# Performance work log

Hardware: AMD Instinct MI355X
Metric: run time of the kernel (lower is better)

Reference implementation:

```python
"""Hybrid autoregressive decoder trunk: one inference step for a prompt group and a sample group that share the same weights.

Layer i (i = 0..DEPTH-1) applies token mixer (i mod 2): 0 = short gated convolution, 1 = dilated sliding-window attention. Every layer is followed by a gated ConvFFN. Pre-RMSNorm is used before every sub-layer.

Inputs
  x_prompt        (BATCH, SEQ, D_MODEL)          positions 0..SEQ-1
  x_sample        (DEC_BATCH, DEC_SEQ, D_MODEL)  positions PAST_LEN..PAST_LEN+DEC_SEQ-1
  state_sc_conv   (N_CONV_LAYERS, DEC_BATCH, 2, D_MODEL)  last 2 conv-input rows
  cache_kv_d1     (N_ATTN_LAYERS, DEC_BATCH, min(128, PAST_LEN), 2, H_SLOT, HEAD_DIM)
  cache_kv_d4     (N_ATTN_LAYERS, DEC_BATCH, min(512, PAST_LEN), 2, H_SLOT, HEAD_DIM)
  cache_kv_d16    (N_ATTN_LAYERS, DEC_BATCH, min(2048, PAST_LEN), 2, H_SLOT, HEAD_DIM)
  state_ffn_conv  (DEPTH, DEC_BATCH, 2, D_FF)    last 2 up-projected gate rows
  followed by the weights.

Output tuple
  (y_prompt (BATCH, SEQ, D_MODEL),
   y_sample (DEC_BATCH, DEC_SEQ, D_MODEL),
   prompt_sc_conv  (N_CONV_LAYERS, BATCH, 2, D_MODEL),
   prompt_kv_d1    (N_ATTN_LAYERS, BATCH, min(128, SEQ), 2, H_SLOT, HEAD_DIM),
   prompt_kv_d4    (N_ATTN_LAYERS, BATCH, min(512, SEQ), 2, H_SLOT, HEAD_DIM),
   prompt_kv_d16   (N_ATTN_LAYERS, BATCH, min(2048, SEQ), 2, H_SLOT, HEAD_DIM),
   prompt_ffn_conv (DEPTH, BATCH, 2, D_FF),
   sample_sc_conv  (N_CONV_LAYERS, DEC_BATCH, 2, D_MODEL),
   sample_kv_d1, sample_kv_d4, sample_kv_d16  (same layout as the cache inputs),
   sample_ffn_conv (DEPTH, DEC_BATCH, 2, D_FF))
"""
import math
import jax, jax.numpy as jnp
from jax import lax
import numpy as np

D_MODEL = 1024
BATCH = 4
SEQ = 4096
DEPTH = 4
DEC_BATCH = 32
DEC_SEQ = 1
PAST_LEN = 8192

N_MIXERS = 2
N_CONV_LAYERS = (DEPTH + 1) // 2
N_ATTN_LAYERS = DEPTH // 2
SC_WIDTH = 3
GROUPS = ((128, 1), (512, 4), (2048, 16))
N_GROUPS = len(GROUPS)
H_SLOT = 8
HEAD_DIM = 64
ATTN_WIDTH = H_SLOT * HEAD_DIM
QKV_WIDTH = N_GROUPS * 3 * ATTN_WIDTH
N_BUCKETS = 32
MAX_DISTANCE = 2048
QB = 128
D_FF = 2816
FFN_CONV_WIDTH = 3
EPS = 1e-6
SCALE = HEAD_DIM ** -0.5
NEG = -1e30


def rmsnorm(x, g):
    xf = x.astype(jnp.float32)
    r = lax.rsqrt(jnp.mean(xf * xf, axis=-1, keepdims=True) + EPS)
    return (xf * r).astype(x.dtype) * g


def causal_dwconv(u, hist, w):
    width = w.shape[0]
    t = u.shape[1]
    uh = jnp.concatenate([hist.astype(u.dtype), u], axis=1)
    out = w[0] * uh[:, 0:t]
    for j in range(1, width):
        out = out + w[j] * uh[:, j:j + t]
    return out, uh[:, uh.shape[1] - (width - 1):]


def shortconv_mixer(h, hist, w_in, conv_w, w_out):
    bg, cg, xv = jnp.split(h @ w_in, 3, axis=-1)
    conv, new_hist = causal_dwconv(cg * xv, hist, conv_w)
    return (bg * conv) @ w_out, new_hist


def convffn(h, hist, w_gate, w_up, conv_w, conv_b, w_down):
    gconv, new_hist = causal_dwconv(h @ w_gate, hist, conv_w)
    return (jax.nn.silu(gconv + conv_b) * (h @ w_up)) @ w_down, new_hist


def project_qkv(h, w_qkv, q_norm, k_norm):
    b, t, _ = h.shape
    p = (h @ w_qkv).reshape(b, t, N_GROUPS, 3, H_SLOT, HEAD_DIM)
    q = rmsnorm(p[:, :, :, 0], q_norm)
    k = rmsnorm(p[:, :, :, 1], k_norm)
    v = p[:, :, :, 2]
    return q, k, v


def _t5_bucket(dist):
    exact = N_BUCKETS // 2
    n = np.asarray(dist, dtype=np.float32)
    large = exact + np.log(np.maximum(n, 1.0) / exact) / math.log(MAX_DISTANCE / exact) * (N_BUCKETS - exact)
    large = np.minimum(np.floor(large), N_BUCKETS - 1)
    return np.where(n < exact, n, large).astype(np.int32)


def _group_biases(rel_bias):
    out = []
    for g, (win, dil) in enumerate(GROUPS):
        bucket = _t5_bucket(dil * np.arange(win // dil + 1))
        out.append(jnp.take(rel_bias, bucket, axis=0)[:, g * H_SLOT:(g + 1) * H_SLOT].T)
    return out


def dilated_branch(q, span_k, span_v, idx, valid, bias):
    idx_c = np.maximum(idx, 0).astype(np.int32)
    kg = jnp.take(span_k, idx_c, axis=1)
    vg = jnp.take(span_v, idx_c, axis=1)
    logits = jnp.einsum('bqhd,bqkhd->bqhk', q, kg, preferred_element_type=jnp.float32) * SCALE
    logits = logits + bias.astype(jnp.float32)[None, None]
    logits = jnp.where(valid[None, :, None, :], logits, NEG)
    m = jnp.max(logits, axis=-1, keepdims=True)
    e = jnp.exp(logits - m)
    s = jnp.sum(e, axis=-1, keepdims=True)
    out = jnp.einsum('bqhk,bqkhd->bqhd', (e / s).astype(span_v.dtype), vg)
    lse = (m + jnp.log(s))[..., 0]
    return out, lse


def merge_groups(outs, lses):
    w = jax.nn.softmax(jnp.stack(lses, axis=0), axis=0)
    out = w[0][..., None].astype(outs[0].dtype) * outs[0]
    for g in range(1, len(outs)):
        out = out + w[g][..., None].astype(outs[g].dtype) * outs[g]
    return out


def dilated_attention_prompt(q, k, v, biases):
    b, t = q.shape[0], q.shape[1]
    pads = []
    for g, (win, dil) in enumerate(GROUPS):
        pw = ((0, 0), (win, 0), (0, 0), (0, 0))
        pads.append((jnp.pad(k[:, :, g], pw), jnp.pad(v[:, :, g], pw)))
    qi = np.arange(QB, dtype=np.int32)[:, None]

    def block(t0):
        qb = lax.dynamic_slice_in_dim(q, t0, QB, axis=1)
        outs, lses = [], []
        for g, (win, dil) in enumerate(GROUPS):
            back = dil * np.arange(win // dil + 1, dtype=np.int32)[None, :]
            span_k = lax.dynamic_slice_in_dim(pads[g][0], t0, win + QB, axis=1)
            span_v = lax.dynamic_slice_in_dim(pads[g][1], t0, win + QB, axis=1)
            valid = (t0 + jnp.asarray(qi - back, dtype=jnp.int32)) >= 0
            o, l = dilated_branch(qb[:, :, g], span_k, span_v, qi + win - back, valid, biases[g])
            outs.append(o)
            lses.append(l)
        return merge_groups(outs, lses)

    out = lax.map(block, jnp.arange(t // QB, dtype=jnp.int32) * QB)
    out = jnp.moveaxis(out, 0, 1).reshape(b, t, ATTN_WIDTH)
    new_cache = []
    for g, (win, dil) in enumerate(GROUPS):
        keep = min(win, t)
        new_cache.append(jnp.stack([k[:, t - keep:, g], v[:, t - keep:, g]], axis=2))
    return out, new_cache


def dilated_attention_sample(q, k, v, caches, biases):
    b, s = q.shape[0], q.shape[1]
    qi = np.arange(s, dtype=np.int32)[:, None]
    outs, lses, new_cache = [], [], []
    for g, (win, dil) in enumerate(GROUPS):
        cache = caches[g]
        keep = cache.shape[1]
        back = dil * np.arange(win // dil + 1, dtype=np.int32)[None, :]
        span_k = jnp.concatenate([cache[:, :, 0], k[:, :, g]], axis=1)
        span_v = jnp.concatenate([cache[:, :, 1], v[:, :, g]], axis=1)
        idx = keep + qi - back
        o, l = dilated_branch(q[:, :, g], span_k, span_v, idx, jnp.asarray(idx >= 0), biases[g])
        outs.append(o)
        lses.append(l)
        n = span_k.shape[1]
        new_cache.append(jnp.stack([span_k[:, n - keep:], span_v[:, n - keep:]], axis=2))
    return merge_groups(outs, lses).reshape(b, s, ATTN_WIDTH), new_cache


def setup_inputs(seed: int = 0) -> dict:
    key = jax.random.key(seed)
    ks = jax.random.split(key, 24)

    def nrm(k, shape, scale):
        return scale * jax.random.normal(k, shape, jnp.float32)

    buf = [min(win, PAST_LEN) for win, _ in GROUPS]
    return {
        'x_prompt': nrm(ks[0], (BATCH, SEQ, D_MODEL), 1.0),
        'x_sample': nrm(ks[1], (DEC_BATCH, DEC_SEQ, D_MODEL), 1.0),
        'state_sc_conv': nrm(ks[2], (N_CONV_LAYERS, DEC_BATCH, SC_WIDTH - 1, D_MODEL), 1.0),
        'cache_kv_d1': nrm(ks[3], (N_ATTN_LAYERS, DEC_BATCH, buf[0], 2, H_SLOT, HEAD_DIM), 1.0),
        'cache_kv_d4': nrm(ks[4], (N_ATTN_LAYERS, DEC_BATCH, buf[1], 2, H_SLOT, HEAD_DIM), 1.0),
        'cache_kv_d16': nrm(ks[5], (N_ATTN_LAYERS, DEC_BATCH, buf[2], 2, H_SLOT, HEAD_DIM), 1.0),
        'state_ffn_conv': nrm(ks[6], (DEPTH, DEC_BATCH, FFN_CONV_WIDTH - 1, D_FF), 1.0),
        'norm_mix': 1.0 + nrm(ks[7], (DEPTH, D_MODEL), 0.02),
        'norm_ffn': 1.0 + nrm(ks[8], (DEPTH, D_MODEL), 0.02),
        'sc_w_in': nrm(ks[9], (N_CONV_LAYERS, D_MODEL, 3 * D_MODEL), D_MODEL ** -0.5),
        'sc_conv_w': nrm(ks[10], (N_CONV_LAYERS, SC_WIDTH, D_MODEL), SC_WIDTH ** -0.5),
        'sc_w_out': nrm(ks[11], (N_CONV_LAYERS, D_MODEL, D_MODEL), D_MODEL ** -0.5),
        'attn_w_qkv': nrm(ks[12], (N_ATTN_LAYERS, D_MODEL, QKV_WIDTH), D_MODEL ** -0.5),
        'attn_q_norm': 1.0 + nrm(ks[13], (N_ATTN_LAYERS, HEAD_DIM), 0.02),
        'attn_k_norm': 1.0 + nrm(ks[14], (N_ATTN_LAYERS, HEAD_DIM), 0.02),
        'attn_w_out': nrm(ks[15], (N_ATTN_LAYERS, ATTN_WIDTH, D_MODEL), ATTN_WIDTH ** -0.5),
        'rel_bias': nrm(ks[16], (N_BUCKETS, N_GROUPS * H_SLOT), 0.5),
        'ffn_w_gate': nrm(ks[17], (DEPTH, D_MODEL, D_FF), D_MODEL ** -0.5),
        'ffn_w_up': nrm(ks[18], (DEPTH, D_MODEL, D_FF), D_MODEL ** -0.5),
        'ffn_conv_w': nrm(ks[19], (DEPTH, FFN_CONV_WIDTH, D_FF), FFN_CONV_WIDTH ** -0.5),
        'ffn_conv_b': nrm(ks[20], (DEPTH, D_FF), 0.02),
        'ffn_w_down': nrm(ks[21], (DEPTH, D_FF, D_MODEL), D_FF ** -0.5),
    }


def reference(x_prompt, x_sample, state_sc_conv, cache_kv_d1, cache_kv_d4, cache_kv_d16, state_ffn_conv,
              norm_mix, norm_ffn, sc_w_in, sc_conv_w, sc_w_out, attn_w_qkv, attn_q_norm, attn_k_norm,
              attn_w_out, rel_bias, ffn_w_gate, ffn_w_up, ffn_conv_w, ffn_conv_b, ffn_w_down):
    biases = _group_biases(rel_bias)
    xp, xs = x_prompt, x_sample
    bp = xp.shape[0]
    sample_caches = (cache_kv_d1, cache_kv_d4, cache_kv_d16)
    p_sc, s_sc, p_ffn, s_ffn = [], [], [], []
    p_kv = [[] for _ in range(N_GROUPS)]
    s_kv = [[] for _ in range(N_GROUPS)]
    for i in range(DEPTH):
        j = i // N_MIXERS
        hp = rmsnorm(xp, norm_mix[i])
        hs = rmsnorm(xs, norm_mix[i])
        if i % N_MIXERS == 0:
            zero = jnp.zeros((bp, SC_WIDTH - 1, D_MODEL), xp.dtype)
            mp, hist_p = shortconv_mixer(hp, zero, sc_w_in[j], sc_conv_w[j], sc_w_out[j])
            ms, hist_s = shortconv_mixer(hs, state_sc_conv[j], sc_w_in[j], sc_conv_w[j], sc_w_out[j])
            p_sc.append(hist_p)
            s_sc.append(hist_s)
        else:
            qp, kp, vp = project_qkv(hp, attn_w_qkv[j], attn_q_norm[j], attn_k_norm[j])
            op, cp = dilated_attention_prompt(qp, kp, vp, biases)
            qs, ks_, vs = project_qkv(hs, attn_w_qkv[j], attn_q_norm[j], attn_k_norm[j])
            os_, cs = dilated_attention_sample(qs, ks_, vs, [c[j] for c in sample_caches], biases)
            mp = op @ attn_w_out[j]
            ms = os_ @ attn_w_out[j]
            for g in range(N_GROUPS):
                p_kv[g].append(cp[g])
                s_kv[g].append(cs[g])
        xp = xp + mp
        xs = xs + ms
        hp = rmsnorm(xp, norm_ffn[i])
        hs = rmsnorm(xs, norm_ffn[i])
        zero_f = jnp.zeros((bp, FFN_CONV_WIDTH - 1, D_FF), xp.dtype)
        fp, fh_p = convffn(hp, zero_f, ffn_w_gate[i], ffn_w_up[i], ffn_conv_w[i], ffn_conv_b[i], ffn_w_down[i])
        fs, fh_s = convffn(hs, state_ffn_conv[i], ffn_w_gate[i], ffn_w_up[i], ffn_conv_w[i], ffn_conv_b[i], ffn_w_down[i])
        p_ffn.append(fh_p)
        s_ffn.append(fh_s)
        xp = xp + fp
        xs = xs + fs
    return (xp, xs,
            jnp.stack(p_sc, axis=0), jnp.stack(p_kv[0], axis=0), jnp.stack(p_kv[1], axis=0),
            jnp.stack(p_kv[2], axis=0), jnp.stack(p_ffn, axis=0),
            jnp.stack(s_sc, axis=0), jnp.stack(s_kv[0], axis=0), jnp.stack(s_kv[1], axis=0),
            jnp.stack(s_kv[2], axis=0), jnp.stack(s_ffn, axis=0))
```

## Files before the change

kernel.hip:

```cpp
#include <hip/hip_runtime.h>
#include <hip/hip_cooperative_groups.h>
#include <cstdio>
#include <cstdint>
#include <cmath>
namespace cg = cooperative_groups;
namespace pg8 {
#define PG8_LAS __attribute__((address_space(3)))
typedef unsigned short bf16_t;
typedef short bf16x8 __attribute__((ext_vector_type(8)));
typedef float f32x4 __attribute__((ext_vector_type(4)));
typedef unsigned u32x4 __attribute__((ext_vector_type(4)));
constexpr int BM = 256, BK = 64, HALF = 128, HTB = HALF * BK * 2  , STAGE_BYTES = 8 * HTB, NXCD = 8, WGM = 8;

__host__ __device__ __forceinline__ int lds_byte(int r, int c) { const int st = (r >> 4) * 2 + (c >> 5), rr = r & 15, cc = c & 31, ob = rr * 64 + cc * 2; return st * 1024 + (ob ^ (((ob >> 9) & 1) << 5)); }
__host__ __device__ __forceinline__ void stage_rc(int b, int& R, int& C) { const int st = b / 1024, sb = b % 1024, swz = sb ^ (((sb >> 9) & 1) << 5); R = (st >> 1) * 16 + swz / 64; C = (st & 1) * 32 + (swz % 64) / 2; }
__host__ __device__ __forceinline__ int perm32(int rho) { const int n = rho >> 4, i = rho & 15; return 8 * (i >> 2) + 4 * n + (i & 3); }

struct Unit { int pm, pn; };
struct Gemm { const bf16_t* A; const bf16_t* Bt; int M, N, K; };

struct StaticOrder {
    int nM, nN, nwg, G, c;
    __host__ __device__ __forceinline__ void init(int M, int N, int G_, int c_) { nM = M / BM; nN = N / BM; nwg = nM * nN; G = G_; c = c_; }
    __host__ __device__ __forceinline__ bool next(int i, Unit& u) const {
        const long L = (long)i * G + c; if (L >= nwg) return false;
        int wgid = (int)L; { const int q = nwg / NXCD, r = nwg % NXCD, xcd = wgid % NXCD, off = wgid / NXCD; wgid = (xcd < r ? xcd * (q + 1) : r * (q + 1) + (xcd - r) * q) + off; }
        const int nig = WGM * nN, gid = wgid / nig, fm = gid * WGM, gsz = (nM - fm) < WGM ? (nM - fm) : WGM;
        u.pm = fm + ((wgid % nig) % gsz); u.pn = (wgid % nig) / gsz; return true;
    }
    __device__ __forceinline__ void a_ready(const Unit&) const {}
    __device__ __forceinline__ void done(const Unit&) const {}
};

__device__ __forceinline__ unsigned cvt_pk_bf16(float lo, float hi) { unsigned r; asm volatile("v_cvt_pk_bf16_f32 %0, %1, %2" : "=v"(r) : "v"(lo), "v"(hi)); return r; }

template <class Epi, class Sched, bool ALIGN_EPI = false, bool SP2 = false>
__device__ __forceinline__ void gemm_phase(PG8_LAS unsigned char* lds, const Gemm g, const Sched& S, const Epi& E, int tid_in) {
    int tid_ = tid_in; asm volatile("" : "+v"(tid_));
    const int tid = tid_, wid = __builtin_amdgcn_readfirstlane(tid >> 6), lane = tid & 63, wr = wid >> 2, wc = wid & 3, fr = lane & 15, fq = lane >> 4;
    const int K = g.K, nt = K / BK;
    unsigned voffA[2], voffB[2];
#pragma unroll
    for (int i = 0; i < 2; ++i) { int R, C; stage_rc(tid * 16 + i * 8192, R, C); const int Rb = Epi::PERM ? ((R & ~31) + perm32(R & 31)) : R;
        const int Ra = Epi::APERM ? (64 * (R >> 6) + 4 * (R & 15) + ((R >> 4) & 3)) : R;
        voffA[i] = (unsigned)(Ra * K + C) * 2u; voffB[i] = (unsigned)(Rb * K + C) * 2u; }
    const size_t kstep = (size_t)(BK * 2);
    const size_t hstep = (size_t)HALF * K * 2;
    const size_t tstep = 2 * hstep;
    const unsigned ldsw = (unsigned)wid * 1024u;
    const int aoff = lds_byte(wr * 64 + fr, fq * 8), boff = lds_byte(wc * 32 + fr, fq * 8);
#define PG8_SA(b, h) (((b) * 2 + (h)) * HTB)
#define PG8_SB(b, h) ((4 + (b) * 2 + (h)) * HTB)
#define PG8_STAGE(bufoff, gbase, voff) do { _Pragma("unroll") for (int _i = 0; _i < 2; ++_i) \
        __builtin_amdgcn_global_load_lds((const unsigned*)((const char*)(gbase) + (voff)[_i]), (PG8_LAS unsigned*)(lds + (bufoff) + ldsw + _i * 8192), 16, 0, 0); } while (0)
#define PG8_LDA(dst, b, h) do { _Pragma("unroll") for (int m = 0; m < 4; ++m) _Pragma("unroll") for (int k = 0; k < 2; ++k) dst[m][k] = *(const PG8_LAS bf16x8*)(lds + PG8_SA(b, h) + aoff + m * 2048 + k * 1024); } while (0)
#define PG8_LDB(dst, b, h) do { _Pragma("unroll") for (int n = 0; n < 2; ++n) _Pragma("unroll") for (int k = 0; k < 2; ++k) dst[n][k] = *(const PG8_LAS bf16x8*)(lds + PG8_SB(b, h) + boff + n * 2048 + k * 1024); } while (0)
#define PG8_MMA(ai, bj, At, Bt) do { __builtin_amdgcn_s_setprio(1); _Pragma("unroll") for (int m = 0; m < 4; ++m) _Pragma("unroll") for (int n = 0; n < 2; ++n) _Pragma("unroll") for (int k = 0; k < 2; ++k) \
        acc[ai][bj][m][n] = __builtin_amdgcn_mfma_f32_16x16x32_bf16(Bt[n][k], At[m][k], acc[ai][bj][m][n], 0, 0, 0); __builtin_amdgcn_s_setprio(0); } while (0)
#define PG8_WAIT_V(n) asm volatile("s_waitcnt vmcnt(" #n ")" ::: "memory")
#define PG8_WAIT_L(n) asm volatile("s_waitcnt lgkmcnt(" #n ")" ::: "memory")
#define PG8_BAR __builtin_amdgcn_s_barrier()
#define PG8_SCHED __builtin_amdgcn_sched_barrier(0)
    Unit cur, nxt; int ui = 0;
    if (!S.next(0, cur)) return;
    f32x4 acc[2][2][4][2];
#pragma unroll
    for (int a = 0; a < 2; ++a)
#pragma unroll
        for (int b = 0; b < 2; ++b)
#pragma unroll
            for (int m = 0; m < 4; ++m)
#pragma unroll
                for (int n = 0; n < 2; ++n) acc[a][b][m][n] = (f32x4){0.f, 0.f, 0.f, 0.f};
    bf16x8 At[4][2], B0[2][2], B1[2][2];
    const char* cA = (const char*)g.A + (size_t)cur.pm * tstep; const char* cB = (const char*)g.Bt + (size_t)cur.pn * tstep;
    S.a_ready(cur);
    if constexpr (SP2) {
        PG8_STAGE(PG8_SB(0, 0), cB, voffB); PG8_STAGE(PG8_SB(0, 1), cB + hstep, voffB); PG8_STAGE(PG8_SA(0, 0), cA, voffA); PG8_STAGE(PG8_SA(0, 1), cA + hstep, voffA);
        if (wr == 1) PG8_BAR;
        PG8_WAIT_V(2); PG8_BAR;
        PG8_STAGE(PG8_SB(1, 0), cB + kstep, voffB); PG8_STAGE(PG8_SA(1, 0), cA + kstep, voffA); PG8_STAGE(PG8_SB(1, 1), cB + hstep + kstep, voffB);
        PG8_WAIT_V(6); PG8_BAR;
    } else {
        PG8_STAGE(PG8_SB(0, 0), cB, voffB); PG8_STAGE(PG8_SA(0, 0), cA, voffA); PG8_STAGE(PG8_SB(0, 1), cB + hstep, voffB); PG8_STAGE(PG8_SA(0, 1), cA + hstep, voffA);
        if (wr == 1) PG8_BAR;
        PG8_WAIT_V(4); PG8_BAR;
        PG8_STAGE(PG8_SB(1, 0), cB + kstep, voffB); PG8_STAGE(PG8_SA(1, 0), cA + kstep, voffA); PG8_STAGE(PG8_SB(1, 1), cB + hstep + kstep, voffB);
        PG8_WAIT_V(6); PG8_BAR;
    }
    for (;;) {
        const bool has_next = S.next(ui + 1, nxt);
        const char* nA = has_next ? (const char*)g.A + (size_t)nxt.pm * tstep : cA; const char* nB = has_next ? (const char*)g.Bt + (size_t)nxt.pn * tstep : cB;
        for (int t = 0; t < nt; t += 2) {
            const bool last = (t == nt - 2);
            const char* a1 = cA + (size_t)(t + 1) * kstep;
            const char* a2 = last ? nA : cA + (size_t)(t + 2) * kstep; const char* b2 = last ? nB : cB + (size_t)(t + 2) * kstep;
            const char* a3 = a2 + kstep; const char* b3 = b2 + kstep;
            if (last && has_next) S.a_ready(nxt);
            if constexpr (SP2) {
            PG8_LDB(B0, 0, 0); PG8_LDB(B1, 0, 1); PG8_SCHED; PG8_LDA(At, 0, 0); PG8_STAGE(PG8_SA(1, 1), a1 + hstep, voffA);
            PG8_WAIT_V(8); PG8_WAIT_L(0); PG8_BAR; PG8_MMA(0, 0, At, B0); PG8_MMA(0, 1, At, B1); PG8_BAR; PG8_SCHED;
            PG8_LDA(At, 0, 1); PG8_STAGE(PG8_SB(0, 0), b2, voffB); PG8_STAGE(PG8_SB(0, 1), b2 + hstep, voffB); PG8_STAGE(PG8_SA(0, 0), a2, voffA);
            PG8_WAIT_V(8); PG8_WAIT_L(0); PG8_BAR; PG8_MMA(1, 0, At, B0); PG8_MMA(1, 1, At, B1); PG8_BAR; PG8_SCHED;
            PG8_LDB(B0, 1, 0); PG8_LDB(B1, 1, 1); PG8_SCHED; PG8_LDA(At, 1, 0); PG8_STAGE(PG8_SA(0, 1), a2 + hstep, voffA);
            PG8_WAIT_V(8); PG8_WAIT_L(0); PG8_BAR; PG8_MMA(0, 0, At, B0); PG8_MMA(0, 1, At, B1); PG8_BAR; PG8_SCHED;
            PG8_LDA(At, 1, 1); PG8_STAGE(PG8_SB(1, 0), b3, voffB); PG8_STAGE(PG8_SB(1, 1), b3 + hstep, voffB); PG8_STAGE(PG8_SA(1, 0), a3, voffA);
            PG8_WAIT_V(8); PG8_WAIT_L(0); PG8_BAR; PG8_MMA(1, 0, At, B0); PG8_MMA(1, 1, At, B1); PG8_BAR; PG8_SCHED;
            } else {
            PG8_LDB(B0, 0, 0); PG8_SCHED; PG8_LDA(At, 0, 0); PG8_STAGE(PG8_SA(1, 1), a1 + hstep, voffA);
            PG8_WAIT_L(8); PG8_BAR; PG8_WAIT_L(0); PG8_MMA(0, 0, At, B0); PG8_BAR; PG8_SCHED;
            PG8_LDB(B1, 0, 1); PG8_STAGE(PG8_SB(0, 0), b2, voffB);
            PG8_BAR; PG8_WAIT_L(0); PG8_MMA(0, 1, At, B1); PG8_BAR;
            PG8_LDA(At, 0, 1); PG8_STAGE(PG8_SA(0, 0), a2, voffA);
            PG8_BAR; PG8_WAIT_L(0); PG8_MMA(1, 0, At, B0); PG8_BAR; PG8_SCHED;
            PG8_STAGE(PG8_SB(0, 1), b2 + hstep, voffB);
            PG8_WAIT_V(6); PG8_BAR; PG8_MMA(1, 1, At, B1); PG8_BAR;
            PG8_LDB(B0, 1, 0); PG8_SCHED; PG8_LDA(At, 1, 0); PG8_STAGE(PG8_SA(0, 1), a2 + hstep, voffA);
            PG8_WAIT_L(8); PG8_BAR; PG8_WAIT_L(0); PG8_MMA(0, 0, At, B0); PG8_BAR; PG8_SCHED;
            PG8_LDB(B1, 1, 1); PG8_STAGE(PG8_SB(1, 0), b3, voffB);
            PG8_BAR; PG8_WAIT_L(0); PG8_MMA(0, 1, At, B1); PG8_BAR;
            PG8_LDA(At, 1, 1); PG8_STAGE(PG8_SA(1, 0), a3, voffA);
            PG8_BAR; PG8_WAIT_L(0); PG8_MMA(1, 0, At, B0); PG8_BAR; PG8_SCHED;
            PG8_STAGE(PG8_SB(1, 1), b3 + hstep, voffB);
            PG8_WAIT_V(6); PG8_BAR; PG8_MMA(1, 1, At, B1); PG8_BAR;
            }
        }
        if constexpr (ALIGN_EPI) { if (wr == 0) PG8_BAR; }
        if constexpr (!Epi::AFTER_DRAIN) { E(acc, cur, wr, wc, fr, fq, ui); S.done(cur); }
        if (!has_next) break;
#pragma unroll
        for (int a = 0; a < 2; ++a)
#pragma unroll
            for (int b = 0; b < 2; ++b)
#pragma unroll
                for (int m = 0; m < 4; ++m)
#pragma unroll
                    for (int n = 0; n < 2; ++n) acc[a][b][m][n] = (f32x4){0.f, 0.f, 0.f, 0.f};
        cur = nxt; cA = nA; cB = nB; ++ui;
        if constexpr (ALIGN_EPI) { if (wr == 1) PG8_BAR; }
    }
    PG8_WAIT_V(0);
    if constexpr (!ALIGN_EPI) { if (wr == 0) PG8_BAR; }
    PG8_BAR;
    if constexpr (Epi::AFTER_DRAIN) { E.fused(acc, cur, wr, wc, fr, fq, lds, wid, lane); S.done(cur); }
#undef PG8_SA
#undef PG8_SB
#undef PG8_STAGE
#undef PG8_LDA
#undef PG8_LDB
#undef PG8_MMA
#undef PG8_WAIT_V
#undef PG8_WAIT_L
#undef PG8_BAR
#undef PG8_SCHED
}
}

constexpr int DM = 1024, NBATCH = 4, SEQ = 4096, M = NBATCH * SEQ, DEPTH = 4, SB = 32, DFF = 2816, NH = 8, HD = 64, AW = 512, QKVW = 4608;
constexpr int NWAVES = 8, NTHR = 512;
constexpr float EPS = 1e-6f, NEGF = -1e30f;

constexpr size_t O_YP = 0;
constexpr size_t O_YS = O_YP + (size_t)M * DM;
constexpr size_t O_PSC = O_YS + (size_t)SB * DM;
constexpr size_t O_PK1 = O_PSC + 2ull * NBATCH * 2 * DM;
constexpr size_t O_PK4 = O_PK1 + 2ull * NBATCH * 128 * 1024;
constexpr size_t O_PK16 = O_PK4 + 2ull * NBATCH * 512 * 1024;
constexpr size_t O_PFFN = O_PK16 + 2ull * NBATCH * 2048 * 1024;
constexpr size_t O_SSC = O_PFFN + 4ull * NBATCH * 2 * DFF;
constexpr size_t O_SK1 = O_SSC + 2ull * SB * 2 * DM;
constexpr size_t O_SK4 = O_SK1 + 2ull * SB * 128 * 1024;
constexpr size_t O_SK16 = O_SK4 + 2ull * SB * 512 * 1024;
constexpr size_t O_SFFN = O_SK16 + 2ull * SB * 2048 * 1024;
constexpr size_t O_END = O_SFFN + 4ull * SB * 2 * DFF;
static_assert(O_END == 215949312ull, "output size");

constexpr size_t MiB = 1u << 20;
constexpr size_t WS_CTL = 0;
constexpr size_t WS_INTAB = 28672;
constexpr size_t WS_WIN = 1 * MiB;
constexpr size_t WS_WOUT = WS_WIN + 2ull * 3072 * 1024 * 2;
constexpr size_t WS_WQKV = WS_WOUT + 2ull * 1024 * 1024 * 2;
constexpr size_t WS_WAO = WS_WQKV + 2ull * 4608 * 1024 * 2;
constexpr size_t WS_WGU = WS_WAO + 2ull * 1024 * 512 * 2;
constexpr size_t WS_WDN = WS_WGU + 4ull * 5632 * 1024 * 2;
constexpr size_t WS_HN = WS_WDN + 4ull * 1024 * 2816 * 2;
constexpr size_t WS_ZB = WS_HN + (size_t)M * DM * 2;
constexpr size_t WS_BGB = WS_ZB + (size_t)M * DM * 2;
constexpr size_t WS_UB = WS_BGB + (size_t)M * DM * 2;
constexpr size_t WS_GB = WS_UB + (size_t)M * DM * 2;
constexpr size_t WS_UPB = WS_GB + (size_t)M * DFF * 2;
constexpr size_t WS_ACT = WS_UPB + (size_t)M * DFF * 2;
constexpr size_t WS_QP = WS_ACT + (size_t)M * DFF * 2;
constexpr size_t WS_KP = WS_QP + 3ull * M * AW * 2;
constexpr size_t WS_VP = WS_KP + 3ull * M * AW * 2;
constexpr size_t WS_OUTG = WS_VP + 3ull * M * AW * 2;
constexpr size_t WS_LSE = WS_OUTG + 3ull * M * AW * 2;
constexpr size_t WS_OB = WS_LSE + 3ull * M * 8 * 4;
constexpr size_t WS_XSA = WS_OB + (size_t)M * AW * 2;
constexpr size_t WS_XSB = WS_XSA + (size_t)SB * DM * 4;
constexpr size_t WS_RAWA = WS_XSB + (size_t)SB * DM * 4;
constexpr size_t WS_RAWO = WS_RAWA + (size_t)SB * QKVW * 4;
constexpr size_t WS_RAWGU = WS_RAWO + (size_t)SB * DM * 4;
constexpr size_t WS_RAWDN = WS_RAWGU + (size_t)SB * 2 * DFF * 4;
constexpr size_t WS_OS = WS_RAWDN + (size_t)SB * DM * 4;
constexpr size_t WS_ASM = WS_OS + (size_t)SB * AW * 4;
constexpr size_t WS_ASG = WS_ASM + (size_t)SB * DM * 2;
constexpr size_t WS_ADN = WS_ASG + (size_t)SB * DM * 2;
constexpr size_t WS_ZC = WS_ADN + (size_t)SB * DFF * 2;
constexpr size_t WS_BGS = WS_ZC + (size_t)SB * DM * 4;
constexpr size_t WS_SSS = WS_BGS + (size_t)SB * DM * 4;
constexpr size_t WS_SSP = WS_SSS + 8ull * SB * 8;
constexpr size_t WS_GH = WS_SSP + 8ull * M * 8;
constexpr size_t WS_PRE = WS_GH + 64ull * 2 * DFF * 4;
constexpr size_t WS_UH = WS_PRE + 64ull * 2 * DFF * 4;
constexpr size_t WS_BIAS = WS_UH + 64ull * 2 * DFF * 4;
constexpr size_t WS_END = WS_BIAS + 3ull * 8 * 160 * 4;
static_assert(WS_WIN % 256 == 0 && WS_HN % 256 == 0 && WS_QP % 256 == 0 && WS_XSA % 256 == 0 && WS_OS % 256 == 0, "alignment");

constexpr int LDS_BYTES = 147456;
constexpr int LDS_CTL_OFF = 131072;
constexpr int LDS_HALO_OFF = 131072 + 512;
constexpr int LDS_RTAB_OFF = LDS_HALO_OFF + 4096;

#define LAS __attribute__((address_space(3)))
typedef unsigned short bf16;
typedef float f32x4 __attribute__((ext_vector_type(4)));
typedef float f32x16 __attribute__((ext_vector_type(16)));
typedef short bf16x8 __attribute__((ext_vector_type(8)));
typedef short s16x4 __attribute__((ext_vector_type(4)));
typedef unsigned u32x4 __attribute__((ext_vector_type(4)));
typedef unsigned u32x2 __attribute__((ext_vector_type(2)));
typedef short v4i16_t __attribute__((ext_vector_type(4)));

__device__ __forceinline__ unsigned cvtpk(float lo, float hi) { return pg8::cvt_pk_bf16(lo, hi); }
__device__ __forceinline__ float bflo(unsigned w) { return __uint_as_float(w << 16); }
__device__ __forceinline__ float bfhi(unsigned w) { return __uint_as_float(w & 0xffff0000u); }
template <int MASK> __device__ __forceinline__ float sx(float v) { return __int_as_float(__builtin_amdgcn_ds_swizzle(__float_as_int(v), (MASK << 10) | 0x1f)); }
__device__ __forceinline__ float add32(float v) { const auto r = __builtin_amdgcn_permlane32_swap(__float_as_uint(v), __float_as_uint(v), false, false); return __uint_as_float(r[0]) + __uint_as_float(r[1]); }
__device__ __forceinline__ float max32(float v) { const auto r = __builtin_amdgcn_permlane32_swap(__float_as_uint(v), __float_as_uint(v), false, false); return fmaxf(__uint_as_float(r[0]), __uint_as_float(r[1])); }
__device__ __forceinline__ float wave_sum(float v) { v += sx<1>(v); v += sx<2>(v); v += sx<4>(v); v += sx<8>(v); v += sx<16>(v); return add32(v); }
__device__ __forceinline__ float wave_max(float v) { v = fmaxf(v, sx<1>(v)); v = fmaxf(v, sx<2>(v)); v = fmaxf(v, sx<4>(v)); v = fmaxf(v, sx<8>(v)); v = fmaxf(v, sx<16>(v)); return max32(v); }
__device__ __forceinline__ float silu_f(float x) { return x / (1.0f + __expf(-x)); }
__device__ __forceinline__ float silu_fast(float x) { return x * __builtin_amdgcn_rcpf(1.0f + __expf(-x)); }
__device__ __forceinline__ int t5_bucket(int dist) {
    if (dist < 16) return dist;
    double large = 16.0 + log((double)dist / 16.0) / log(128.0) * 16.0;
    int b = (int)floor(large);
    return b > 31 ? 31 : b;
}

struct Ctx {
    LAS unsigned char* lds; int tid, lane, wave, G, bid;
    const float* const* in;
    float* out; unsigned char* ws;
};

struct TItem { const float* W; int K, N; bf16* WT; int drow, k0, n0; const float* gamma; };
__device__ __forceinline__ void transpose_issue(const TItem& t, int lane, f32x4 (&v)[8]) {
#pragma unroll
    for (int i = 0; i < 8; ++i) { const int kk = (lane >> 3) + 8 * i; v[i] = __builtin_nontemporal_load((const f32x4*)(t.W + (size_t)(t.k0 + kk) * t.N + t.n0 + 4 * (lane & 7))); }
}
__device__ __forceinline__ void transpose_finish(const TItem& t, int lane, const f32x4 (&v)[8], LAS float* scr) {
#pragma unroll
    for (int i = 0; i < 8; ++i) { const int kk = (lane >> 3) + 8 * i; f32x4 w = v[i]; if (t.gamma) w *= t.gamma[t.k0 + kk];
        LAS float* d = scr + kk * 33 + 4 * (lane & 7); d[0] = w[0]; d[1] = w[1]; d[2] = w[2]; d[3] = w[3]; }
    asm volatile("s_waitcnt lgkmcnt(0)" ::: "memory");
    const int c = lane & 7;
#pragma unroll
    for (int j = 0; j < 4; ++j) { const int n = (lane >> 3) + 8 * j; const LAS float* s = scr + (8 * c) * 33 + n;
        u32x4 o; o.x = cvtpk(s[0 * 33], s[1 * 33]); o.y = cvtpk(s[2 * 33], s[3 * 33]); o.z = cvtpk(s[4 * 33], s[5 * 33]); o.w = cvtpk(s[6 * 33], s[7 * 33]);
        *(u32x4*)(t.WT + (size_t)(t.drow + n) * t.K + t.k0 + 8 * c) = o; }
    asm volatile("s_waitcnt lgkmcnt(0)" ::: "memory");
}
__host__ __device__ __forceinline__ int drow_in(int n0) {
    if (n0 < 1024) return 2048 + n0;
    if (n0 < 2048) { const int c = n0 - 1024; return 256 * (c >> 7) + (c & 127); }
    const int c = n0 - 2048; return 256 * (c >> 7) + 128 + (c & 127);
}
__host__ __device__ __forceinline__ int drow_qkv(int n0) {
    const int tile = n0 >> 8, hh = (n0 & 255) >> 6, dd = n0 & 63;
    return 256 * tile + 128 * (dd >> 5) + 32 * hh + (dd & 31);
}
__host__ __device__ __forceinline__ int drow_gu(int n0, int up) { return 256 * (n0 >> 7) + 128 * up + (n0 & 127); }

template <int KEEP> __device__ __forceinline__ void shift_copy_range(const float* src, float* dst, long lo, long hi, int tid) {
    constexpr unsigned PER = (unsigned)(KEEP - 1) * 256u;
    constexpr int UNR = 8;
    for (long i0 = lo + tid; i0 < hi; i0 += UNR * NTHR) { f32x4 v[UNR]; unsigned e[UNR];
#pragma unroll
        for (int q = 0; q < UNR; ++q) { const long i = i0 + q * NTHR; const unsigned ii = (unsigned)(i < hi ? i : hi - 1), seg = ii / PER, off = ii % PER;
            e[q] = seg * (unsigned)(KEEP * 256) + off; v[q] = __builtin_nontemporal_load((const f32x4*)src + 256 + e[q]); }
#pragma unroll
        for (int q = 0; q < UNR; ++q) if (i0 + q * NTHR < hi) __builtin_nontemporal_store(v[q], (f32x4*)dst + e[q]); }
}
constexpr long CP_T1 = 64l * 127 * 256, CP_T4 = 64l * 511 * 256, CP_T16 = 64l * 2047 * 256, CP_TOT = CP_T1 + CP_T4 + CP_T16;
constexpr long CP_CH = 16384;
constexpr int CP_NCH = (int)((CP_TOT + CP_CH - 1) / CP_CH);
constexpr int CW_SGU = 4224;
constexpr int CW_CPNEXT = 3584, CW_DONE = 3648;
__device__ __forceinline__ void copy_chunk(const Ctx& F, int c) {
    const long lo = (long)c * CP_CH, hi = lo + CP_CH < CP_TOT ? lo + CP_CH : CP_TOT;
    { const long l = lo, h = hi < CP_T1 ? hi : CP_T1; if (l < h) shift_copy_range<128>(F.in[3], F.out + O_SK1, l, h, F.tid); }
    { const long l = (lo > CP_T1 ? lo : CP_T1) - CP_T1, h = (hi < CP_T1 + CP_T4 ? hi : CP_T1 + CP_T4) - CP_T1; if (l < h) shift_copy_range<512>(F.in[4], F.out + O_SK4, l, h, F.tid); }
    { const long l = (lo > CP_T1 + CP_T4 ? lo : CP_T1 + CP_T4) - (CP_T1 + CP_T4), h = hi - (CP_T1 + CP_T4); if (l < h) shift_copy_range<2048>(F.in[5], F.out + O_SK16, l, h, F.tid); }
}
__device__ __forceinline__ void copy_while(const Ctx& F, int phase_slot, unsigned ngemm) {
    unsigned* ctl = (unsigned*)F.ws; LAS int* tk = (LAS int*)(F.lds + LDS_CTL_OFF + 64);
    for (;;) {
        __syncthreads();
        if (F.tid == 0) { int c = -1;
            const unsigned d = ngemm == ~0u ? 0u : __hip_atomic_load(ctl + CW_DONE + 64 * phase_slot, __ATOMIC_RELAXED, __HIP_MEMORY_SCOPE_AGENT);
            if (d < ngemm) { c = (int)__hip_atomic_fetch_add(ctl + CW_CPNEXT, 1u, __ATOMIC_RELAXED, __HIP_MEMORY_SCOPE_AGENT); if (c >= CP_NCH) c = -1; }
            *tk = c; }
        __syncthreads();
        const int c = *tk; if (c < 0) break;
        copy_chunk(F, c);
    }
}
__device__ __forceinline__ void gemm_done(const Ctx& F, int phase_slot) {
    __syncthreads(); if (F.tid == 0) __hip_atomic_fetch_add((unsigned*)F.ws + CW_DONE + 64 * phase_slot, 1u, __ATOMIC_RELAXED, __HIP_MEMORY_SCOPE_AGENT);
}

typedef unsigned long long u64;
__device__ __forceinline__ u64 ss_fix(float ss) { return (u64)(ss * 4294967296.0f); }
__device__ __forceinline__ void norm_row(const float* xrow, const float* gamma, bf16* orow, unsigned long long* ss, int lane) {
    const f32x4* xr = (const f32x4*)xrow + lane; (void)gamma;
    f32x4 v[4]; float s = 0.f;
#pragma unroll
    for (int j = 0; j < 4; ++j) { v[j] = xr[64 * j]; s += (v[j].x * v[j].x + v[j].y * v[j].y) + (v[j].z * v[j].z + v[j].w * v[j].w); }
    s = wave_sum(s); if (lane == 0) *ss = ss_fix(s);
    u32x2* o8 = (u32x2*)orow + lane;
#pragma unroll
    for (int j = 0; j < 4; ++j) { u32x2 w; w.x = cvtpk(v[j].x, v[j].y); w.y = cvtpk(v[j].z, v[j].w); o8[64 * j] = w; }
}
__device__ __forceinline__ float rs_of(const u64* p) { const float ss = (float)(*p) * 2.3283064365386963e-10f; return 1.0f / sqrtf(ss * (1.0f / DM) + EPS); }
__device__ __forceinline__ void prologue_phase(const Ctx& F) {
    LAS float* scr = (LAS float*)(F.lds + F.wave * 16384);
    const int gw = F.bid * NWAVES + F.wave, NGW = F.G * NWAVES;
    constexpr int I_IN = 16 * 96, I_OUT = 16 * 32, I_QKV = 16 * 144, I_AO = 8 * 32, I_G = 16 * 88, I_DN = 44 * 32;
    constexpr int T_IN = 2 * I_IN, T_OUT = 2 * I_OUT, T_QKV = 2 * I_QKV, T_AO = 2 * I_AO, T_G = 4 * I_G, T_DN = 4 * I_DN;
    constexpr int NITEMS = T_IN + T_OUT + T_QKV + T_AO + 2 * T_G + T_DN;
    auto decode = [&](int it) -> TItem { TItem t; int r = it; t.gamma = nullptr;
        if (r < T_IN) { const int l = r / I_IN, q = r % I_IN, kb = q / 96, nb = q % 96; t.W = F.in[9] + (size_t)l * 1024 * 3072; t.K = 1024; t.N = 3072; t.WT = (bf16*)(F.ws + WS_WIN) + (size_t)l * 3072 * 1024; t.drow = drow_in(32 * nb); t.k0 = 64 * kb; t.n0 = 32 * nb; t.gamma = F.in[7] + (size_t)(2 * l) * DM; return t; } r -= T_IN;
        if (r < T_OUT) { const int l = r / I_OUT, q = r % I_OUT, kb = q / 32, nb = q % 32; t.W = F.in[11] + (size_t)l * 1024 * 1024; t.K = 1024; t.N = 1024; t.WT = (bf16*)(F.ws + WS_WOUT) + (size_t)l * 1024 * 1024; t.drow = 32 * nb; t.k0 = 64 * kb; t.n0 = 32 * nb; return t; } r -= T_OUT;
        if (r < T_QKV) { const int l = r / I_QKV, q = r % I_QKV, kb = q / 144, nb = q % 144; t.W = F.in[12] + (size_t)l * 1024 * 4608; t.K = 1024; t.N = 4608; t.WT = (bf16*)(F.ws + WS_WQKV) + (size_t)l * 4608 * 1024; t.drow = drow_qkv(32 * nb); t.k0 = 64 * kb; t.n0 = 32 * nb; t.gamma = F.in[7] + (size_t)(2 * l + 1) * DM; return t; } r -= T_QKV;
        if (r < T_AO) { const int l = r / I_AO, q = r % I_AO, kb = q / 32, nb = q % 32; t.W = F.in[15] + (size_t)l * 512 * 1024; t.K = 512; t.N = 1024; t.WT = (bf16*)(F.ws + WS_WAO) + (size_t)l * 1024 * 512; t.drow = 32 * nb; t.k0 = 64 * kb; t.n0 = 32 * nb; return t; } r -= T_AO;
        if (r < 2 * T_G) { const int up = r >= T_G ? 1 : 0; r -= up * T_G; const int l = r / I_G, q = r % I_G, kb = q / 88, nb = q % 88; t.W = F.in[17 + up] + (size_t)l * 1024 * 2816; t.K = 1024; t.N = 2816; t.WT = (bf16*)(F.ws + WS_WGU) + (size_t)l * 5632 * 1024; t.drow = drow_gu(32 * nb, up); t.k0 = 64 * kb; t.n0 = 32 * nb; t.gamma = F.in[8] + (size_t)l * DM; return t; } r -= 2 * T_G;
        { const int l = r / I_DN, q = r % I_DN, kb = q / 32, nb = q % 32; t.W = F.in[21] + (size_t)l * 2816 * 1024; t.K = 2816; t.N = 1024; t.WT = (bf16*)(F.ws + WS_WDN) + (size_t)l * 1024 * 2816; t.drow = 32 * nb; t.k0 = 64 * kb; t.n0 = 32 * nb; return t; } };
    if (gw < NITEMS) { TItem cur = decode(gw); f32x4 va[8]; transpose_issue(cur, F.lane, va);
        for (int it = gw; it < NITEMS; it += NGW) { const bool more = it + NGW < NITEMS; TItem nxt = cur; f32x4 vb[8];
            if (more) { nxt = decode(it + NGW); transpose_issue(nxt, F.lane, vb); }
            transpose_finish(cur, F.lane, va, scr);
            if (more) { cur = nxt;
#pragma unroll
                for (int q = 0; q < 8; ++q) va[q] = vb[q]; } } }
    { f32x4 va[4], vb[4];
      if (gw < M) {
#pragma unroll
          for (int q = 0; q < 4; ++q) va[q] = __builtin_nontemporal_load((const f32x4*)(F.in[0] + (size_t)gw * DM) + F.lane + 64 * q);
          for (int m = gw; m < M; m += NGW) { const bool more = m + NGW < M;
              if (more) {
#pragma unroll
                  for (int q = 0; q < 4; ++q) vb[q] = __builtin_nontemporal_load((const f32x4*)(F.in[0] + (size_t)(m + NGW) * DM) + F.lane + 64 * q); }
              float sacc = 0.f;
#pragma unroll
              for (int q = 0; q < 4; ++q) sacc += (va[q].x * va[q].x + va[q].y * va[q].y) + (va[q].z * va[q].z + va[q].w * va[q].w);
              sacc = wave_sum(sacc); if (F.lane == 0) ((unsigned long long*)(F.ws + WS_SSP))[m] = ss_fix(sacc);
              u32x2* o8 = (u32x2*)((bf16*)(F.ws + WS_HN) + (size_t)m * DM) + F.lane;
#pragma unroll
              for (int q = 0; q < 4; ++q) { u32x2 w; w.x = cvtpk(va[q].x, va[q].y); w.y = cvtpk(va[q].z, va[q].w); o8[64 * q] = w; }
              if (more) {
#pragma unroll
                  for (int q = 0; q < 4; ++q) va[q] = vb[q]; } } } }
    { const size_t gt0 = (size_t)F.bid * NTHR + F.tid, ngt0 = (size_t)F.G * NTHR; unsigned long long* ssp = (unsigned long long*)(F.ws + WS_SSP) + M;
      for (size_t e = gt0; e < 7ull * M; e += ngt0) ssp[e] = 0ull; }
    { const int gw2 = F.bid * NWAVES + F.wave;
      if (gw2 < SB) { const int row = gw2; const f32x4* xr = (const f32x4*)(F.in[1] + (size_t)row * DM) + F.lane; float sacc = 0.f;
          u32x2* o8 = (u32x2*)((bf16*)(F.ws + WS_ASM) + (size_t)row * DM) + F.lane;
#pragma unroll
          for (int q = 0; q < 4; ++q) { const f32x4 v = xr[64 * q]; sacc += (v.x * v.x + v.y * v.y) + (v.z * v.z + v.w * v.w); u32x2 w; w.x = cvtpk(v.x, v.y); w.y = cvtpk(v.z, v.w); o8[64 * q] = w; }
          sacc = wave_sum(sacc); if (F.lane == 0) ((unsigned long long*)(F.ws + WS_SSS))[row] = ss_fix(sacc); }
      if (F.bid == 0 && F.tid >= SB && F.tid < 8 * SB) ((unsigned long long*)(F.ws + WS_SSS))[F.tid] = 0ull; }
    if (F.tid < 15) { const int e = F.bid * 15 + F.tid;
        if (e < 3 * 8 * 160) { const int g = e / 1280, h = (e / 160) & 7, jj = e % 160 - 16;
            ((float*)(F.ws + WS_BIAS))[e] = (jj >= 0 && jj <= 128) ? F.in[16][t5_bucket((1 << (2 * g)) * jj) * 24 + g * 8 + h] : NEGF; } }
    if (F.G * 15 < 3 * 8 * 160 && F.bid == 0) for (int e = F.G * 15 + F.tid; e < 3 * 8 * 160; e += NTHR) { const int g = e / 1280, h = (e / 160) & 7, jj = e % 160 - 16;
        ((float*)(F.ws + WS_BIAS))[e] = (jj >= 0 && jj <= 128) ? F.in[16][t5_bucket((1 << (2 * g)) * jj) * 24 + g * 8 + h] : NEGF; }
}

__device__ __forceinline__ void preload_rtab(const Ctx& F, const pg8::StaticOrder& S, const u64* ssp) {
    LAS float* rt = (LAS float*)(F.lds + LDS_RTAB_OFF);
    if (F.tid < 256) { u64 v[6]; bool ok[6];
#pragma unroll
        for (int i = 0; i < 6; ++i) { pg8::Unit u; ok[i] = S.next(i, u); v[i] = ok[i] ? ssp[u.pm * 256 + F.tid] : 0ull; }
#pragma unroll
        for (int i = 0; i < 6; ++i) if (ok[i]) rt[i * 256 + F.tid] = 1.0f / sqrtf((float)v[i] * 2.3283064365386963e-10f * (1.0f / DM) + EPS); }
    __syncthreads();
}
using pg8::Unit;
typedef f32x4 AccT[2][2][4][2];
__device__ __forceinline__ u32x4 pack8(const f32x4& a, const f32x4& b) { u32x4 w; w.x = cvtpk(a[0], a[1]); w.y = cvtpk(a[2], a[3]); w.z = cvtpk(b[0], b[1]); w.w = cvtpk(b[2], b[3]); return w; }

struct EpiIn {
    static constexpr bool PERM = true, AFTER_DRAIN = false, APERM = false;
    bf16* Z; bf16* BG; float* psc; const LAS float* rt;
    __device__ __forceinline__ void operator()(const f32x4 (&acc)[2][2][4][2], const Unit& u, int wr, int wc, int fr, int fq, int ui) const {
        const int row0 = u.pm * 256 + wr * 64 + fr;
        if (u.pn < 8) {
            const int ch = u.pn * 128 + wc * 32 + 8 * fq;
#pragma unroll
            for (int ai = 0; ai < 2; ++ai)
#pragma unroll
                for (int m = 0; m < 4; ++m) { const int row = row0 + ai * 128 + m * 16; const float r = rt[ui * 256 + (row & 255)], r2 = r * r;
                    const f32x4 z0 = (acc[ai][0][m][0] * acc[ai][1][m][0]) * r2, z1 = (acc[ai][0][m][1] * acc[ai][1][m][1]) * r2;
                    *(u32x4*)(Z + (size_t)row * DM + ch) = pack8(z0, z1);
                    const int t = row & (SEQ - 1);
                    if (t >= SEQ - 2) { float* p = psc + ((size_t)(row >> 12) * 2 + (t - (SEQ - 2))) * DM + ch; *(f32x4*)p = z0; *(f32x4*)(p + 4) = z1; } }
        } else {
#pragma unroll
            for (int ai = 0; ai < 2; ++ai)
#pragma unroll
                for (int m = 0; m < 4; ++m) { const int row = row0 + ai * 128 + m * 16; const float r = rt[ui * 256 + (row & 255)];
#pragma unroll
                    for (int bj = 0; bj < 2; ++bj) { const int ch = (u.pn - 8) * 256 + bj * 128 + wc * 32 + 8 * fq;
                        *(u32x4*)(BG + (size_t)row * DM + ch) = pack8(acc[ai][bj][m][0] * r, acc[ai][bj][m][1] * r); } }
        }
    }
};
struct EpiRes {
    static constexpr bool PERM = true, AFTER_DRAIN = false, APERM = false;
    const float* xin32; bf16* xb; u64* ss_next; float* yout;
    __device__ __forceinline__ void operator()(const f32x4 (&acc)[2][2][4][2], const Unit& u, int wr, int wc, int fr, int fq, int ui) const {
        const int row0 = u.pm * 256 + wr * 64 + fr, col0 = u.pn * 256 + wc * 32 + 8 * fq;
#pragma unroll
        for (int ai = 0; ai < 2; ++ai) {
            f32x4 x[4][2][2];
            if (xin32) {
#pragma unroll
                for (int m = 0; m < 4; ++m)
#pragma unroll
                    for (int bj = 0; bj < 2; ++bj) { const float* p = xin32 + (size_t)(row0 + ai * 128 + m * 16) * DM + col0 + bj * 128; x[m][bj][0] = __builtin_nontemporal_load((const f32x4*)p); x[m][bj][1] = __builtin_nontemporal_load((const f32x4*)(p + 4)); }
            } else { u32x4 w[4][2];
#pragma unroll
                for (int m = 0; m < 4; ++m)
#pragma unroll
                    for (int bj = 0; bj < 2; ++bj) w[m][bj] = *(const u32x4*)(xb + (size_t)(row0 + ai * 128 + m * 16) * DM + col0 + bj * 128);
#pragma unroll
                for (int m = 0; m < 4; ++m)
#pragma unroll
                    for (int bj = 0; bj < 2; ++bj) { const u32x4 q = w[m][bj]; x[m][bj][0] = (f32x4){bflo(q.x), bfhi(q.x), bflo(q.y), bfhi(q.y)}; x[m][bj][1] = (f32x4){bflo(q.z), bfhi(q.z), bflo(q.w), bfhi(q.w)}; } }
#pragma unroll
            for (int m = 0; m < 4; ++m) { const int row = row0 + ai * 128 + m * 16; const size_t off = (size_t)row * DM + col0; float ss = 0.f;
#pragma unroll
                for (int bj = 0; bj < 2; ++bj) { const f32x4 x0 = x[m][bj][0] + acc[ai][bj][m][0], x1 = x[m][bj][1] + acc[ai][bj][m][1];
                    if (yout) { __builtin_nontemporal_store(x0, (f32x4*)(yout + off + bj * 128)); __builtin_nontemporal_store(x1, (f32x4*)(yout + off + bj * 128 + 4)); }
                    else { *(u32x4*)(xb + off + bj * 128) = pack8(x0, x1);
                        ss += (x0[0] * x0[0] + x0[1] * x0[1]) + (x0[2] * x0[2] + x0[3] * x0[3]) + (x1[0] * x1[0] + x1[1] * x1[1]) + (x1[2] * x1[2] + x1[3] * x1[3]); } }
                if (!yout) { ss += sx<16>(ss); ss = add32(ss); if (fq == 0) atomicAdd(ss_next + row, ss_fix(ss)); } }
            asm volatile("" ::: "memory"); }
    }
};
struct EpiGU {
    static constexpr bool PERM = true, AFTER_DRAIN = false, APERM = false;
    bf16* GB; bf16* UPB; float* pffn; const u64* ssp;
    __device__ __forceinline__ void operator()(const f32x4 (&acc)[2][2][4][2], const Unit& u, int wr, int wc, int fr, int fq, int ui) const {
        const int row0 = u.pm * 256 + wr * 64 + fr, ch = u.pn * 128 + wc * 32 + 8 * fq;
#pragma unroll
        for (int ai = 0; ai < 2; ++ai)
#pragma unroll
            for (int m = 0; m < 4; ++m) { const int row = row0 + ai * 128 + m * 16; const float r = rs_of(ssp + row);
                const f32x4 g0 = acc[ai][0][m][0] * r, g1 = acc[ai][0][m][1] * r;
                *(u32x4*)(GB + (size_t)row * DFF + ch) = pack8(g0, g1);
                *(u32x4*)(UPB + (size_t)row * DFF + ch) = pack8(acc[ai][1][m][0] * r, acc[ai][1][m][1] * r);
                const int t = row & (SEQ - 1);
                if (t >= SEQ - 2) { float* p = pffn + ((size_t)(row >> 12) * 2 + (t - (SEQ - 2))) * DFF + ch; *(f32x4*)p = g0; *(f32x4*)(p + 4) = g1; } }
    }
};
struct EpiQKV {
    static constexpr bool PERM = true, AFTER_DRAIN = false, APERM = false;
    bf16* QP; const float* qn; long kdiff; float* outp; int j; const LAS float* rt;
    __device__ __forceinline__ void operator()(const f32x4 (&acc)[2][2][4][2], const Unit& u, int wr, int wc, int fr, int fq, int ui) const {
        const int g = u.pn / 6, s = (u.pn % 6) >> 1, h = 4 * (u.pn & 1) + wc;
        const int lg = 2 * g, dil = 1 << lg, Lg = SEQ >> lg, keep = 128 << lg;
        const int row0 = u.pm * 256 + wr * 64 + fr;
        bf16* dstb = QP + (size_t)s * (3ull * M * AW);
        const size_t pkoff = (g == 0 ? O_PK1 : (g == 1 ? O_PK4 : O_PK16)) + (size_t)j * NBATCH * keep * 1024;
        float* pk = outp + pkoff;
        f32x4 w[2][2];
        { const float* nw = qn + (s == 1 ? kdiff : 0l);
#pragma unroll
            for (int bj = 0; bj < 2; ++bj)
#pragma unroll
                for (int n = 0; n < 2; ++n) w[bj][n] = *(const f32x4*)(nw + 32 * bj + 8 * fq + 4 * n); }
#pragma unroll
        for (int ai = 0; ai < 2; ++ai)
#pragma unroll
            for (int m = 0; m < 4; ++m) { const int row = row0 + ai * 128 + m * 16, b = row >> 12, t = row & (SEQ - 1);
                f32x4 v[2][2]; const float rr = rt[ui * 256 + (row & 255)];
#pragma unroll
                for (int bj = 0; bj < 2; ++bj)
#pragma unroll
                    for (int n = 0; n < 2; ++n) v[bj][n] = acc[ai][bj][m][n] * rr;
                if (s < 2) { float ss = 0.f;
#pragma unroll
                    for (int bj = 0; bj < 2; ++bj)
#pragma unroll
                        for (int n = 0; n < 2; ++n) ss += (v[bj][n][0] * v[bj][n][0] + v[bj][n][1] * v[bj][n][1]) + (v[bj][n][2] * v[bj][n][2] + v[bj][n][3] * v[bj][n][3]);
                    ss += sx<16>(ss); ss = add32(ss);
                    const float r = 1.0f / sqrtf(ss * (1.0f / HD) + EPS);
#pragma unroll
                    for (int bj = 0; bj < 2; ++bj)
#pragma unroll
                        for (int n = 0; n < 2; ++n) v[bj][n] = (v[bj][n] * r) * w[bj][n]; }
                const int res = t & (dil - 1), tt = t >> lg;
                const size_t prow = (size_t)((g * NBATCH + b) * NH + h) * SEQ + (size_t)res * Lg + tt;
#pragma unroll
                for (int bj = 0; bj < 2; ++bj) *(u32x4*)(dstb + prow * HD + 32 * bj + 8 * fq) = pack8(v[bj][0], v[bj][1]);
                if (s >= 1 && t >= SEQ - keep) {
                    float* p = pk + ((((size_t)b * keep + (t - (SEQ - keep))) * 2 + (s - 1)) * NH + h) * HD + 8 * fq;
#pragma unroll
                    for (int bj = 0; bj < 2; ++bj)
#pragma unroll
                        for (int n = 0; n < 2; ++n) __builtin_nontemporal_store(v[bj][n], (f32x4*)(p + 32 * bj + 4 * n)); } }
    }
};

__device__ __forceinline__ float dpp_shr1(float old, float src) { return __int_as_float(__builtin_amdgcn_update_dpp(__float_as_int(old), __float_as_int(src), 0x111, 0xf, 0xf, false)); }
__device__ __forceinline__ float dpp_shr2(float old, float src) { return __int_as_float(__builtin_amdgcn_update_dpp(__float_as_int(old), __float_as_int(src), 0x112, 0xf, 0xf, false)); }
__device__ __forceinline__ float dpp_ror1(float src) { return __int_as_float(__builtin_amdgcn_update_dpp(0, __float_as_int(src), 0x121, 0xf, 0xf, false)); }
__device__ __forceinline__ float dpp_ror2(float src) { return __int_as_float(__builtin_amdgcn_update_dpp(0, __float_as_int(src), 0x122, 0xf, 0xf, false)); }
struct EpiGUF {
    static constexpr bool PERM = true, AFTER_DRAIN = false, APERM = true;
    bf16* ACT; float* pffn; const LAS float* rt; const float* cw; const float* cb; float* GH; float* PRE; float* UH; LAS float* halo;
    __device__ __forceinline__ void operator()(const f32x4 (&acc)[2][2][4][2], const Unit& u, int wr, int wc, int fr, int fq, int ui) const {
        const int row0 = u.pm * 256 + wr * 64 + 4 * fr, ch = u.pn * 128 + wc * 32 + 8 * fq;
        f32x4 w0[2], w1[2], w2[2], bb[2];
#pragma unroll
        for (int n = 0; n < 2; ++n) { w0[n] = *(const f32x4*)(cw + ch + 4 * n); w1[n] = *(const f32x4*)(cw + DFF + ch + 4 * n); w2[n] = *(const f32x4*)(cw + 2 * DFF + ch + 4 * n); bb[n] = *(const f32x4*)(cb + ch + 4 * n); }
        f32x4 G[2][4][2], U[2][4][2];
#pragma unroll
        for (int ai = 0; ai < 2; ++ai)
#pragma unroll
            for (int m = 0; m < 4; ++m) { const float r = rt[ui * 256 + wr * 64 + 4 * fr + ai * 128 + m];
#pragma unroll
                for (int n = 0; n < 2; ++n) { G[ai][m][n] = acc[ai][0][m][n] * r; U[ai][m][n] = acc[ai][1][m][n] * r; } }
        if (fr == 15) {
#pragma unroll
            for (int ai = 0; ai < 2; ++ai)
#pragma unroll
                for (int q = 0; q < 2; ++q)
#pragma unroll
                    for (int n = 0; n < 2; ++n) *(LAS f32x4*)(halo + ((((ai * 2 + wr) * 4 + wc) * 4 + fq) * 2 + q) * 8 + 4 * n) = G[ai][2 + q][n];
            if (wr == 1) {
#pragma unroll
                for (int q = 0; q < 2; ++q) { float* gp = GH + ((size_t)u.pm * 2 + q) * DFF + ch; *(f32x4*)gp = G[1][2 + q][0]; *(f32x4*)(gp + 4) = G[1][2 + q][1];
                    if ((u.pm & 15) == 15) { float* p = pffn + ((size_t)(u.pm >> 4) * 2 + q) * DFF + ch; *(f32x4*)p = G[1][2 + q][0]; *(f32x4*)(p + 4) = G[1][2 + q][1]; } } } }
        asm volatile("s_waitcnt lgkmcnt(0)" ::: "memory"); __builtin_amdgcn_s_barrier(); asm volatile("" ::: "memory");
#pragma unroll
        for (int ai = 0; ai < 2; ++ai) {
            f32x4 h63[2], h62[2];
            const bool have = (wr == 1) || (ai == 1);
            const int sai = wr == 1 ? ai : 0, swr = wr == 1 ? 0 : 1;
#pragma unroll
            for (int n = 0; n < 2; ++n) { const LAS float* hp = halo + ((((sai * 2 + swr) * 4 + wc) * 4 + fq) * 2) * 8 + 4 * n;
                const f32x4 r63 = *(const LAS f32x4*)(hp + 8), r62 = *(const LAS f32x4*)(hp);
                h63[n] = have ? r63 : (f32x4){0.f, 0.f, 0.f, 0.f}; h62[n] = have ? r62 : (f32x4){0.f, 0.f, 0.f, 0.f}; }
            f32x4 o[4][2], pr0[2], pr1[2];
#pragma unroll
            for (int n = 0; n < 2; ++n)
#pragma unroll
                for (int e = 0; e < 4; ++e) {
                    const float g0 = G[ai][0][n][e], g1 = G[ai][1][n][e], g2 = G[ai][2][n][e], g3 = G[ai][3][n][e];
                    const float s3 = dpp_shr1(h63[n][e], g3), s2 = dpp_shr1(h62[n][e], g2);
                    const float a = w0[n][e], b = w1[n][e], c = w2[n][e], d = bb[n][e];
                    const float p0 = a * s2 + b * s3 + c * g0 + d, p1 = a * s3 + b * g0 + c * g1 + d, p2 = a * g0 + b * g1 + c * g2 + d, p3 = a * g1 + b * g2 + c * g3 + d;
                    pr0[n][e] = p0; pr1[n][e] = p1;
                    o[0][n][e] = silu_fast(p0) * U[ai][0][n][e]; o[1][n][e] = silu_fast(p1) * U[ai][1][n][e]; o[2][n][e] = silu_fast(p2) * U[ai][2][n][e]; o[3][n][e] = silu_fast(p3) * U[ai][3][n][e]; }
#pragma unroll
            for (int m = 0; m < 4; ++m) *(u32x4*)(ACT + (size_t)(row0 + ai * 128 + m) * DFF + ch) = pack8(o[m][0], o[m][1]);
            if (ai == 0 && wr == 0 && fr == 0) {
                float* pp = PRE + ((size_t)u.pm * 2) * DFF + ch; *(f32x4*)pp = pr0[0]; *(f32x4*)(pp + 4) = pr0[1]; *(f32x4*)(pp + DFF) = pr1[0]; *(f32x4*)(pp + DFF + 4) = pr1[1];
                float* up = UH + ((size_t)u.pm * 2) * DFF + ch; *(f32x4*)up = U[0][0][0]; *(f32x4*)(up + 4) = U[0][0][1]; *(f32x4*)(up + DFF) = U[0][1][0]; *(f32x4*)(up + DFF + 4) = U[0][1][1]; }
        }
    }
};
__device__ __forceinline__ void ffn_fixup_panel(const Ctx& F, int pm, const float* GH, const float* PRE, const float* UH, const float* cw, bf16* ACT) {
    if ((pm & 15) != 0) {
        for (int e = F.tid; e < 2 * 352; e += NTHR) { const int rr = e / 352, c = (e % 352) * 8;
            const float* pp = PRE + ((size_t)pm * 2 + rr) * DFF + c; const float* up = UH + ((size_t)pm * 2 + rr) * DFF + c;
            const float* g0 = GH + ((size_t)(pm - 1) * 2 + 0) * DFF + c; const float* g1 = GH + ((size_t)(pm - 1) * 2 + 1) * DFF + c;
            const f32x4 pa = *(const f32x4*)pp, pb = *(const f32x4*)(pp + 4), ua = *(const f32x4*)up, ub = *(const f32x4*)(up + 4), ga = *(const f32x4*)g1, gb = *(const f32x4*)(g1 + 4);
            const f32x4 w0a = *(const f32x4*)(cw + c), w0b = *(const f32x4*)(cw + c + 4);
            f32x4 xa = pa + w0a * ga, xb = pb + w0b * gb;
            if (rr == 0) { const f32x4 ha = *(const f32x4*)g0, hb = *(const f32x4*)(g0 + 4), w1a = *(const f32x4*)(cw + DFF + c), w1b = *(const f32x4*)(cw + DFF + c + 4);
                xa = pa + w0a * ha + w1a * ga; xb = pb + w0b * hb + w1b * gb; }
            f32x4 oa, ob;
#pragma unroll
            for (int q = 0; q < 4; ++q) { oa[q] = silu_f(xa[q]) * ua[q]; ob[q] = silu_f(xb[q]) * ub[q]; }
            *(u32x4*)(ACT + (size_t)(pm * 256 + rr) * DFF + c) = pack8(oa, ob); }
    }
    asm volatile("s_waitcnt vmcnt(0)" ::: "memory"); __syncthreads();
}

__device__ __forceinline__ void conv_ew_phase(const Ctx& F, const bf16* Z, const bf16* BG, const float* cw  , bf16* UB, int ewid, int ewn) {
    if (ewid < 0) return;
    const size_t gt = (size_t)ewid * NTHR + F.tid, ngt = (size_t)ewn * NTHR;
    const int c = (int)(gt & 127) * 8;
    const f32x4 w0a = *(const f32x4*)(cw + c), w0b = *(const f32x4*)(cw + c + 4), w1a = *(const f32x4*)(cw + DM + c), w1b = *(const f32x4*)(cw + DM + c + 4), w2a = *(const f32x4*)(cw + 2 * DM + c), w2b = *(const f32x4*)(cw + 2 * DM + c + 4);
    constexpr size_t TOT = (size_t)M * 128; constexpr int UN = 4;
    for (size_t i0 = gt; i0 < TOT; i0 += UN * ngt) { u32x4 z2[UN], z1[UN], z0[UN], bg[UN];
#pragma unroll
        for (int q = 0; q < UN; ++q) { const size_t i = i0 + q * ngt < TOT ? i0 + q * ngt : gt; const int row = (int)(i >> 7), t = row & (SEQ - 1);
            z2[q] = *(const u32x4*)(Z + (size_t)row * DM + c); z1[q] = (u32x4){0u, 0u, 0u, 0u}; z0[q] = (u32x4){0u, 0u, 0u, 0u};
            if (t >= 1) z1[q] = *(const u32x4*)(Z + (size_t)(row - 1) * DM + c);
            if (t >= 2) z0[q] = *(const u32x4*)(Z + (size_t)(row - 2) * DM + c);
            bg[q] = *(const u32x4*)(BG + (size_t)row * DM + c); }
#pragma unroll
        for (int q = 0; q < UN; ++q) { const size_t i = i0 + q * ngt; if (i < TOT) { const int row = (int)(i >> 7); float o[8];
#pragma unroll
            for (int p = 0; p < 4; ++p) { const float wl0 = p < 2 ? w0a[2 * p] : w0b[2 * p - 4], wh0 = p < 2 ? w0a[2 * p + 1] : w0b[2 * p - 3];
                const float wl1 = p < 2 ? w1a[2 * p] : w1b[2 * p - 4], wh1 = p < 2 ? w1a[2 * p + 1] : w1b[2 * p - 3];
                const float wl2 = p < 2 ? w2a[2 * p] : w2b[2 * p - 4], wh2 = p < 2 ? w2a[2 * p + 1] : w2b[2 * p - 3];
                o[2 * p] = bflo(bg[q][p]) * (wl0 * bflo(z0[q][p]) + wl1 * bflo(z1[q][p]) + wl2 * bflo(z2[q][p]));
                o[2 * p + 1] = bfhi(bg[q][p]) * (wh0 * bfhi(z0[q][p]) + wh1 * bfhi(z1[q][p]) + wh2 * bfhi(z2[q][p])); }
            u32x4 w; w.x = cvtpk(o[0], o[1]); w.y = cvtpk(o[2], o[3]); w.z = cvtpk(o[4], o[5]); w.w = cvtpk(o[6], o[7]);
            *(u32x4*)(UB + (size_t)row * DM + c) = w; } } }
}
__device__ __forceinline__ void ffn_ew_phase(const Ctx& F, const bf16* GB, const bf16* UPB, const float* cw  , const float* cb, bf16* ACT) {
    const size_t gt = (size_t)F.bid * NTHR + F.tid, ngt = (size_t)F.G * NTHR;
    for (size_t i = gt; i < (size_t)M * 352; i += ngt) { const int row = (int)(i / 352), c = (int)(i % 352) * 8, t = row & (SEQ - 1);
        const u32x4 g2 = *(const u32x4*)(GB + (size_t)row * DFF + c);
        u32x4 g1 = (u32x4){0u, 0u, 0u, 0u}, g0 = (u32x4){0u, 0u, 0u, 0u};
        if (t >= 1) g1 = *(const u32x4*)(GB + (size_t)(row - 1) * DFF + c);
        if (t >= 2) g0 = *(const u32x4*)(GB + (size_t)(row - 2) * DFF + c);
        const u32x4 up = *(const u32x4*)(UPB + (size_t)row * DFF + c);
        float w0[8], w1[8], w2[8], bb[8];
        *(f32x4*)(w0) = *(const f32x4*)(cw + c); *(f32x4*)(w0 + 4) = *(const f32x4*)(cw + c + 4);
        *(f32x4*)(w1) = *(const f32x4*)(cw + DFF + c); *(f32x4*)(w1 + 4) = *(const f32x4*)(cw + DFF + c + 4);
        *(f32x4*)(w2) = *(const f32x4*)(cw + 2 * DFF + c); *(f32x4*)(w2 + 4) = *(const f32x4*)(cw + 2 * DFF + c + 4);
        *(f32x4*)(bb) = *(const f32x4*)(cb + c); *(f32x4*)(bb + 4) = *(const f32x4*)(cb + c + 4);
        float o[8];
#pragma unroll
        for (int q = 0; q < 4; ++q) {
            const float a = w0[2 * q] * bflo(g0[q]) + w1[2 * q] * bflo(g1[q]) + w2[2 * q] * bflo(g2[q]) + bb[2 * q];
            const float b = w0[2 * q + 1] * bfhi(g0[q]) + w1[2 * q + 1] * bfhi(g1[q]) + w2[2 * q + 1] * bfhi(g2[q]) + bb[2 * q + 1];
            o[2 * q] = silu_f(a) * bflo(up[q]); o[2 * q + 1] = silu_f(b) * bfhi(up[q]); }
        u32x4 w; w.x = cvtpk(o[0], o[1]); w.y = cvtpk(o[2], o[3]); w.z = cvtpk(o[4], o[5]); w.w = cvtpk(o[6], o[7]);
        *(u32x4*)(ACT + (size_t)row * DFF + c) = w; }
}
__device__ __forceinline__ void merge_phase(const Ctx& F, const bf16* OUTG, const float* LSE, bf16* OB, int ewid, int ewn) {
    if (ewid < 0) return;
    const size_t gt = (size_t)ewid * NTHR + F.tid, ngt = (size_t)ewn * NTHR;
    const int c = (int)(gt & 63) * 8, h = c >> 6;
    constexpr size_t TOT = (size_t)M * 64; constexpr int UN = 3;
    for (size_t i0 = gt; i0 < TOT; i0 += UN * ngt) { float l0[UN], l1[UN], l2[UN]; u32x4 a[UN], b[UN], d[UN];
#pragma unroll
        for (int q = 0; q < UN; ++q) { const size_t i = i0 + q * ngt < TOT ? i0 + q * ngt : gt; const int row = (int)(i >> 6);
            l0[q] = LSE[(size_t)row * 8 + h]; l1[q] = LSE[((size_t)M + row) * 8 + h]; l2[q] = LSE[((size_t)2 * M + row) * 8 + h];
            a[q] = *(const u32x4*)(OUTG + (size_t)row * AW + c); b[q] = *(const u32x4*)(OUTG + ((size_t)M + row) * AW + c); d[q] = *(const u32x4*)(OUTG + ((size_t)2 * M + row) * AW + c); }
#pragma unroll
        for (int q = 0; q < UN; ++q) { const size_t i = i0 + q * ngt; if (i < TOT) { const int row = (int)(i >> 6);
            const float mx = fmaxf(l0[q], fmaxf(l1[q], l2[q])); float e0 = __expf(l0[q] - mx), e1 = __expf(l1[q] - mx), e2 = __expf(l2[q] - mx); const float inv = 1.0f / (e0 + e1 + e2); e0 *= inv; e1 *= inv; e2 *= inv;
            u32x4 w;
#pragma unroll
            for (int p = 0; p < 4; ++p) w[p] = cvtpk(e0 * bflo(a[q][p]) + e1 * bflo(b[q][p]) + e2 * bflo(d[q][p]), e0 * bfhi(a[q][p]) + e1 * bfhi(b[q][p]) + e2 * bfhi(d[q][p]));
            *(u32x4*)(OB + (size_t)row * AW + c) = w; } } }
}

constexpr int KV_ROWB = 144;
constexpr int LDS_VS = 384 * KV_ROWB, LDS_TAB = 2 * LDS_VS;
__device__ __forceinline__ s16x4 vtr(const LAS unsigned char* p) { return __builtin_bit_cast(s16x4, __builtin_amdgcn_ds_read_tr16_b64_v4i16((LAS v4i16_t*)p)); }
struct AttnItem { int g, b, h, res, c, lg, tt0; size_t rowbase; };
__device__ __forceinline__ AttnItem attn_decode(int item) {
    AttnItem t; t.g = item >> 9; const int rem = item & 511, bh = rem >> 4, sub = rem & 15; t.b = bh >> 3; t.h = bh & 7; t.lg = 2 * t.g;
    t.res = t.g == 0 ? 0 : (t.g == 1 ? (sub >> 2) : sub); t.c = t.g == 0 ? sub : (t.g == 1 ? (sub & 3) : 0);
    t.rowbase = (size_t)((t.g * NBATCH + t.b) * NH + t.h) * SEQ + (size_t)t.res * (SEQ >> t.lg); t.tt0 = t.c * 256; return t;
}
__device__ __forceinline__ void attn_issue(const AttnItem& t, const bf16* KP, const bf16* VP, int tid, u32x4 (&kr)[6], u32x4 (&vr)[6], const bf16* QP, const float* biasw, bf16x8 (&qf)[2][2], float& tabv) {
    { const int lane = tid & 63, wave = tid >> 6, qi = lane & 15, grp = lane >> 4;
#pragma unroll
      for (int q2 = 0; q2 < 2; ++q2) { const bf16* qrow = QP + (t.rowbase + t.tt0 + 16 * (wave * 2 + q2) + qi) * HD; qf[q2][0] = *(const bf16x8*)(qrow + 8 * grp); qf[q2][1] = *(const bf16x8*)(qrow + 32 + 8 * grp); }
      tabv = biasw[(t.g * 8 + t.h) * 160 + (tid < 160 ? tid : 0)]; }
#pragma unroll
    for (int q = 0; q < 6; ++q) { const int idx = tid + q * NTHR, r = idx >> 3, ch = idx & 7, tt = t.tt0 - 128 + r;
        kr[q] = (u32x4){0u, 0u, 0u, 0u}; vr[q] = (u32x4){0u, 0u, 0u, 0u};
        if (tt >= 0) { kr[q] = *(const u32x4*)(KP + (t.rowbase + tt) * HD + ch * 8); vr[q] = *(const u32x4*)(VP + (t.rowbase + tt) * HD + ch * 8); } }
}
__device__ __forceinline__ void attn_phase(const Ctx& F, const bf16* QP, const bf16* KP, const bf16* VP, bf16* OUTG, float* LSE) {
    LAS float* tab = (LAS float*)(F.lds + LDS_TAB);
    const int lane = F.lane, qi = lane & 15, grp = lane >> 4;
    u32x4 kr[6], vr[6]; bf16x8 qnx[2][2]; float tabv = 0.f;
    const float* biasw = (const float*)(F.ws + WS_BIAS);
    if (F.bid < 1536) { const AttnItem t0 = attn_decode(F.bid); attn_issue(t0, KP, VP, F.tid, kr, vr, QP, biasw, qnx, tabv); }
    for (int item = F.bid; item < 1536; item += F.G) {
        const AttnItem t = attn_decode(item);
        const int g = t.g, b = t.b, h = t.h, res = t.res, c = t.c, lg = t.lg, dil = 1 << lg, tt0 = t.tt0; const size_t rowbase = t.rowbase;
        __syncthreads();
#pragma unroll
        for (int q = 0; q < 6; ++q) { const int idx = F.tid + q * NTHR, r = idx >> 3, ch = idx & 7;
            *(LAS u32x4*)(F.lds + r * KV_ROWB + ch * 16) = kr[q]; *(LAS u32x4*)(F.lds + LDS_VS + r * KV_ROWB + ch * 16) = vr[q]; }
        if (F.tid < 160) tab[F.tid] = tabv * 1.4426950408889634f;
        __syncthreads();
        bf16x8 qfa[2][2];
#pragma unroll
        for (int q2 = 0; q2 < 2; ++q2) { qfa[q2][0] = qnx[q2][0]; qfa[q2][1] = qnx[q2][1]; }
        if (item + F.G < 1536) { const AttnItem tn = attn_decode(item + F.G); attn_issue(tn, KP, VP, F.tid, kr, vr, QP, biasw, qnx, tabv); }
#pragma unroll
        for (int q2 = 0; q2 < 2; ++q2) {
            const int qt = F.wave * 2 + q2, tq = tt0 + 16 * qt + qi;
            const bf16x8 qf0 = qfa[q2][0], qf1 = qfa[q2][1];
            f32x4 s[9];
            const LAS unsigned char* kbase = F.lds + (16 * qt + qi) * KV_ROWB + grp * 16;
#pragma unroll
            for (int kb = 0; kb < 9; ++kb) {
                const bf16x8 k0 = *(const LAS bf16x8*)(kbase + kb * 16 * KV_ROWB), k1 = *(const LAS bf16x8*)(kbase + kb * 16 * KV_ROWB + 64);
                f32x4 z = (f32x4){0.f, 0.f, 0.f, 0.f};
                z = __builtin_amdgcn_mfma_f32_16x16x32_bf16(k0, qf0, z, 0, 0, 0);
                s[kb] = __builtin_amdgcn_mfma_f32_16x16x32_bf16(k1, qf1, z, 0, 0, 0); }
            float bv[9][4];
#pragma unroll
            for (int kb = 0; kb < 9; ++kb)
#pragma unroll
                for (int r = 0; r < 4; ++r) bv[kb][r] = tab[qi + 144 - (16 * kb + 4 * grp + r)];
            float mx = -3.0e38f;
#pragma unroll
            for (int kb = 0; kb < 9; ++kb)
#pragma unroll
                for (int r = 0; r < 4; ++r) s[kb][r] = fmaf(s[kb][r], 0.125f * 1.4426950408889634f, bv[kb][r]);
            { const float limf = c == 0 ? (float)(128 - 16 * qt - 4 * grp) : -1.0e9f;
#pragma unroll
              for (int kb = 0; kb < 9; ++kb)
#pragma unroll
                  for (int r = 0; r < 4; ++r) s[kb][r] = fmaf(__builtin_amdgcn_fmed3f(limf - (float)(16 * kb + r), 0.f, 1.f), NEGF, s[kb][r]); }
#pragma unroll
            for (int kb = 0; kb < 9; ++kb) mx = fmaxf(mx, fmaxf(fmaxf(s[kb][0], s[kb][1]), fmaxf(s[kb][2], s[kb][3])));
            mx = fmaxf(mx, sx<16>(mx)); mx = max32(mx);
            float sum = 0.f;
#pragma unroll
            for (int kb = 0; kb < 9; ++kb)
#pragma unroll
                for (int r = 0; r < 4; ++r) { const float p = __builtin_amdgcn_exp2f(s[kb][r] - mx); s[kb][r] = p; sum += p; }
            sum += sx<16>(sum); sum = add32(sum);
            f32x4 o[4];
#pragma unroll
            for (int d = 0; d < 4; ++d) o[d] = (f32x4){0.f, 0.f, 0.f, 0.f};
            const LAS unsigned char* vbase = F.lds + LDS_VS + (16 * qt + 4 * grp + (qi >> 2)) * KV_ROWB + (qi & 3) * 8;
#pragma unroll
            for (int kk = 0; kk < 5; ++kk) {
                u32x4 pw; pw.x = cvtpk(s[2 * kk][0], s[2 * kk][1]); pw.y = cvtpk(s[2 * kk][2], s[2 * kk][3]);
                if (kk < 4) { pw.z = cvtpk(s[2 * kk + 1 < 9 ? 2 * kk + 1 : 8][0], s[2 * kk + 1 < 9 ? 2 * kk + 1 : 8][1]); pw.w = cvtpk(s[2 * kk + 1 < 9 ? 2 * kk + 1 : 8][2], s[2 * kk + 1 < 9 ? 2 * kk + 1 : 8][3]); }
                else { pw.z = 0u; pw.w = 0u; }
                const bf16x8 pf = __builtin_bit_cast(bf16x8, pw);
                const int hi_rows = kk < 4 ? 16 : 0;
                bf16x8 vf[4];
#pragma unroll
                for (int d = 0; d < 4; ++d) {
                    const s16x4 lo = vtr(vbase + (32 * kk) * KV_ROWB + d * 32), hi = vtr(vbase + (32 * kk + hi_rows) * KV_ROWB + d * 32);
                    vf[d] = (bf16x8){lo[0], lo[1], lo[2], lo[3], hi[0], hi[1], hi[2], hi[3]}; }
#pragma unroll
                for (int d = 0; d < 4; ++d) o[d] = __builtin_amdgcn_mfma_f32_16x16x32_bf16(vf[d], pf, o[d], 0, 0, 0); }
            const float inv = 1.0f / sum;
            const size_t token = (size_t)b * SEQ + (size_t)tq * dil + res;
            bf16* op = OUTG + ((size_t)g * M + token) * AW + h * HD + 4 * grp;
#pragma unroll
            for (int d = 0; d < 4; ++d) { u32x2 w; w.x = cvtpk(o[d][0] * inv, o[d][1] * inv); w.y = cvtpk(o[d][2] * inv, o[d][3] * inv); *(u32x2*)(op + 16 * d) = w; }
            if (grp == 0) LSE[((size_t)g * M + token) * 8 + h] = (mx + __builtin_amdgcn_logf(sum)) * 0.6931471805599453f;
        }
    }
}

__device__ __forceinline__ void sample_attn_phase(const Ctx& F, int j, const float* RAW, float* OS) {
    LAS float* sq = (LAS float*)(F.lds);
    LAS float* sk = sq + 192;
    LAS float* sv = sk + 192;
    LAS float* slog = sv + 192;
    LAS float* sstat = slog + 396;
    LAS float* spart = sstat + 8;
    const int lane = F.lane;
    const float* biasw = (const float*)(F.ws + WS_BIAS);
    for (int it = F.G - 1 - F.bid; it < SB * NH; it += F.G) {
        const int b = it >> 3, h = it & 7;
        __syncthreads();
        for (int u = F.wave; u < 9; u += NWAVES) { const int g = u / 3, s = u % 3, d = lane;
            const int col = (g * 6 + s * 2 + (h >> 2)) * 256 + (d >> 5) * 128 + (h & 3) * 32 + (d & 31);
            float v = RAW[(size_t)b * QKVW + col];
            if (s < 2) { const float ss = wave_sum(v * v); const float r = 1.0f / sqrtf(ss * (1.0f / HD) + EPS); v = (v * r) * F.in[s == 0 ? 13 : 14][j * HD + d]; }
            (s == 0 ? sq : (s == 1 ? sk : sv))[g * 64 + d] = v;
            if (s >= 1) { const int keep = 128 << (2 * g); const size_t ob = g == 0 ? O_SK1 : (g == 1 ? O_SK4 : O_SK16);
                F.out[ob + ((((size_t)(j * SB + b) * keep + (keep - 1)) * 2 + (s - 1)) * NH + h) * HD + d] = v; } }
        __syncthreads();
        { f32x4 kv[13];
#pragma unroll
          for (int it2 = 0; it2 < 13; ++it2) { const int kidx = it2 * 32 + F.wave * 4 + (lane >> 4); const int kx = kidx < 387 ? kidx : 386, g = kx / 129, jj = kx % 129, keep = 128 << (2 * g), dil = 1 << (2 * g);
              const float* cache = F.in[3 + g];
              const int rowi = jj == 0 ? 0 : (keep - dil * jj);
              kv[it2] = *(const f32x4*)(cache + ((((size_t)(j * SB + b) * keep + rowi) * 2 + 0) * NH + h) * HD + 4 * (lane & 15)); }
#pragma unroll
          for (int it2 = 0; it2 < 13; ++it2) { const int kidx = it2 * 32 + F.wave * 4 + (lane >> 4); const bool act = kidx < 387; const int kx = act ? kidx : 386, g = kx / 129, jj = kx % 129;
              f32x4 kk = kv[it2]; if (jj == 0) kk = *(const LAS f32x4*)(sk + g * 64 + 4 * (lane & 15));
              const f32x4 qv = *(const LAS f32x4*)(sq + g * 64 + 4 * (lane & 15));
              float d = (kk[0] * qv[0] + kk[1] * qv[1]) + (kk[2] * qv[2] + kk[3] * qv[3]);
              d += sx<1>(d); d += sx<2>(d); d += sx<4>(d); d += sx<8>(d);
              if (act && (lane & 15) == 0) slog[g * 132 + jj] = d * 0.125f + biasw[(g * 8 + h) * 160 + 16 + jj]; } }
        __syncthreads();
        if (F.wave < 3) { const int g = F.wave;
            const float v0 = slog[g * 132 + lane], v1 = slog[g * 132 + 64 + lane], v2 = lane == 0 ? slog[g * 132 + 128] : -3.0e38f;
            const float m = wave_max(fmaxf(v0, fmaxf(v1, v2)));
            const float e0 = __expf(v0 - m), e1 = __expf(v1 - m), e2 = lane == 0 ? __expf(v2 - m) : 0.f;
            const float ssum = wave_sum(e0 + e1 + e2);
            slog[g * 132 + lane] = e0; slog[g * 132 + 64 + lane] = e1; if (lane == 0) { slog[g * 132 + 128] = e2; sstat[g * 2] = m + __logf(ssum); sstat[g * 2 + 1] = 1.0f / ssum; } }
        __syncthreads();
        { float a[3] = {0.f, 0.f, 0.f};
#pragma unroll
          for (int g = 0; g < 3; ++g) { const int keep = 128 << (2 * g), dil = 1 << (2 * g); const float* cache = F.in[3 + g];
              const float* vb = cache + ((((size_t)(j * SB + b) * keep) * 2 + 1) * NH + h) * HD + lane;
              float vv[17];
#pragma unroll
              for (int q = 0; q < 17; ++q) { const int jj = F.wave + 8 * q; const int rowi = (jj == 0 || jj > 128) ? 0 : (keep - dil * jj); vv[q] = vb[(size_t)rowi * 2 * NH * HD]; }
#pragma unroll
              for (int q = 0; q < 17; ++q) { const int jj = F.wave + 8 * q; if (jj <= 128) { const float v = jj == 0 ? sv[g * 64 + lane] : vv[q]; a[g] += slog[g * 132 + jj] * v; } } }
#pragma unroll
          for (int g = 0; g < 3; ++g) spart[(F.wave * 3 + g) * 64 + lane] = a[g]; }
        __syncthreads();
        if (F.tid < 64) { const int d = F.tid;
            const float l0 = sstat[0], l1 = sstat[2], l2 = sstat[4], mx = fmaxf(l0, fmaxf(l1, l2));
            const float w0 = __expf(l0 - mx), w1 = __expf(l1 - mx), w2 = __expf(l2 - mx), inv = 1.0f / (w0 + w1 + w2);
            float o0 = 0.f, o1 = 0.f, o2 = 0.f;
#pragma unroll
            for (int w = 0; w < 8; ++w) { o0 += spart[(w * 3 + 0) * 64 + d]; o1 += spart[(w * 3 + 1) * 64 + d]; o2 += spart[(w * 3 + 2) * 64 + d]; }
            OS[(size_t)b * AW + h * HD + d] = (w0 * o0 * sstat[1] + w1 * o1 * sstat[3] + w2 * o2 * sstat[5]) * inv; }
    }
    __syncthreads();
}

__device__ __forceinline__ bf16x8 pack_frag(const float (&x)[8]) { u32x4 w; w.x = cvtpk(x[0], x[1]); w.y = cvtpk(x[2], x[3]); w.z = cvtpk(x[4], x[5]); w.w = cvtpk(x[6], x[7]); return __builtin_bit_cast(bf16x8, w); }
__device__ __forceinline__ int tile_row(int tile, int c, int NP) { return tile < NP ? 256 * (tile >> 3) + 16 * (tile & 7) + (c & 15) + 128 * (c >> 4) : tile * 32 + c; }
template <class LA, class EP> __device__ __forceinline__ void skinny_gemm(const Ctx& F, const LA& la, const EP& ep, const bf16* Wt, int N, int K, int NP, int first, int nworkers) {
    const int ntiles = N >> 5;
    if (first < 0 || first >= nworkers || first >= ntiles) return;
    LAS float* red = (LAS float*)F.lds;
    const int lane = F.lane, col = lane & 31, half = lane >> 5, kslice = K >> 3, kbeg = F.wave * kslice;
    for (int tile = first; tile < ntiles; tile += nworkers) {
        f32x16 acc;
#pragma unroll
        for (int r = 0; r < 16; ++r) acc[r] = 0.f;
        const bf16* wrow = Wt + (size_t)tile_row(tile, col, NP) * K + kbeg + 16 * half;
#pragma unroll 4
        for (int kb = 0; kb < kslice; kb += 32) {
            const bf16x8 b0 = *(const bf16x8*)(wrow + kb), b1 = *(const bf16x8*)(wrow + kb + 8);
            const bf16x8 a0 = la.frag(col, kbeg + kb + 16 * half), a1 = la.frag(col, kbeg + kb + 16 * half + 8);
            acc = __builtin_amdgcn_mfma_f32_32x32x16_bf16(a0, b0, acc, 0, 0, 0);
            acc = __builtin_amdgcn_mfma_f32_32x32x16_bf16(a1, b1, acc, 0, 0, 0); }
        __syncthreads();
#pragma unroll
        for (int r = 0; r < 16; ++r) { const int row = (r & 3) + 8 * (r >> 2) + 4 * half; red[(F.wave * 32 + row) * 33 + col] = acc[r]; }
        __syncthreads();
        { const int row = F.tid >> 4, c0 = F.tid & 15; float v0 = 0.f, v1 = 0.f;
#pragma unroll
          for (int w = 0; w < 8; ++w) { v0 += red[(w * 32 + row) * 33 + c0]; v1 += red[(w * 32 + row) * 33 + c0 + 16]; }
          ep(tile, row, c0, v0, v1); }
    }
    __syncthreads();
}
struct LoadBf16 { const bf16* A; int K;
    __device__ __forceinline__ bf16x8 frag(int row, int k) const { return *(const bf16x8*)(A + (size_t)row * K + k); } };
struct LoadMulF32 { const float* P; const float* Q; int K;
    __device__ __forceinline__ bf16x8 frag(int row, int k) const { const f32x4 p0 = *(const f32x4*)(P + (size_t)row * K + k), p1 = *(const f32x4*)(P + (size_t)row * K + k + 4), q0 = *(const f32x4*)(Q + (size_t)row * K + k), q1 = *(const f32x4*)(Q + (size_t)row * K + k + 4);
        float x[8];
#pragma unroll
        for (int q = 0; q < 4; ++q) { x[q] = p0[q] * q0[q]; x[4 + q] = p1[q] * q1[q]; }
        return pack_frag(x); } };
struct LoadF32 { const float* P; int K;
    __device__ __forceinline__ bf16x8 frag(int row, int k) const { const f32x4 p0 = *(const f32x4*)(P + (size_t)row * K + k), p1 = *(const f32x4*)(P + (size_t)row * K + k + 4);
        float x[8];
#pragma unroll
        for (int q = 0; q < 4; ++q) { x[q] = p0[q]; x[4 + q] = p1[q]; }
        return pack_frag(x); } };
__device__ __forceinline__ bf16 f2bf1(float x) { return (bf16)(cvtpk(x, 0.f) & 0xffffu); }
struct EpiSIn { const u64* ss; const float* hist; const float* cw; float* ZC; float* BGs; float* hout;
    __device__ __forceinline__ void operator()(int tile, int row, int c0, float v0, float v1) const {
        const float r = rs_of(ss + row);
        if (tile < 64) { const int ch = 128 * (tile >> 3) + 16 * (tile & 7) + c0; const float z = (r * v0) * (r * v1);
            const float h0 = hist[((size_t)row * 2 + 0) * DM + ch], h1 = hist[((size_t)row * 2 + 1) * DM + ch];
            ZC[(size_t)row * DM + ch] = cw[ch] * h0 + cw[DM + ch] * h1 + cw[2 * DM + ch] * z;
            hout[((size_t)row * 2 + 0) * DM + ch] = h1; hout[((size_t)row * 2 + 1) * DM + ch] = z; }
        else { const int ch = (tile - 64) * 32 + c0; BGs[(size_t)row * DM + ch] = r * v0; BGs[(size_t)row * DM + ch + 16] = r * v1; } } };
struct EpiSRes { const float* xs_in; float* xs_out; const float* gamma_next; bf16* as_next; u64* ss_next; float* yout;
    __device__ __forceinline__ void operator()(int tile, int row, int c0, float v0, float v1) const {
        const int col = tile * 32 + c0; const float x0 = xs_in[(size_t)row * DM + col] + v0, x1 = xs_in[(size_t)row * DM + col + 16] + v1;
        if (xs_out) { xs_out[(size_t)row * DM + col] = x0; xs_out[(size_t)row * DM + col + 16] = x1; }
        if (yout) { yout[(size_t)row * DM + col] = x0; yout[(size_t)row * DM + col + 16] = x1; }
        if (as_next) { as_next[(size_t)row * DM + col] = f2bf1(x0); as_next[(size_t)row * DM + col + 16] = f2bf1(x1);
            float p = x0 * x0 + x1 * x1; p += sx<1>(p); p += sx<2>(p); p += sx<4>(p); p += sx<8>(p);
            if (c0 == 0) atomicAdd(ss_next + row, ss_fix(p)); } } };
struct EpiSGU { const u64* ss; const float* hist; const float* cw; const float* cb; bf16* ADN; float* hout;
    __device__ __forceinline__ void operator()(int tile, int row, int c0, float v0, float v1) const {
        const float r = rs_of(ss + row);
        const int ch = 128 * (tile >> 3) + 16 * (tile & 7) + c0; const float G = r * v0, U = r * v1;
        const float h0 = hist[((size_t)row * 2 + 0) * DFF + ch], h1 = hist[((size_t)row * 2 + 1) * DFF + ch];
        const float pre = cw[ch] * h0 + cw[DFF + ch] * h1 + cw[2 * DFF + ch] * G + cb[ch];
        ADN[(size_t)row * DFF + ch] = f2bf1(silu_f(pre) * U);
        hout[((size_t)row * 2 + 0) * DFF + ch] = h1; hout[((size_t)row * 2 + 1) * DFF + ch] = G; } };
struct EpiSQKV { const u64* ss; float* RAW;
    __device__ __forceinline__ void operator()(int tile, int row, int c0, float v0, float v1) const {
        const float r = rs_of(ss + row);
        RAW[(size_t)row * QKVW + tile * 32 + c0] = r * v0; RAW[(size_t)row * QKVW + tile * 32 + c0 + 16] = r * v1; } };


#define XB_TMO      128
#define XB_XCNT(j)  (256  + 64 * (j))
#define XB_XSUB(j)  (1280 + 64 * (j))
#define XB_XGEN(j)  (2304 + 64 * (j))
#define XB_TOP      3328
#define XB_TOPGEN   3392
#define XCD_BAR_WORDS 3456
#define XB_SPIN_CAP (1u << 18)

__device__ __forceinline__ unsigned xb_ld(unsigned* p)              { return __hip_atomic_load(p, __ATOMIC_RELAXED, __HIP_MEMORY_SCOPE_AGENT); }
__device__ __forceinline__ unsigned xb_add(unsigned* p, unsigned v) { return __hip_atomic_fetch_add(p, v, __ATOMIC_RELAXED, __HIP_MEMORY_SCOPE_AGENT); }
__device__ __forceinline__ unsigned xb_xcc_id() { return (unsigned)__builtin_amdgcn_s_getreg((3 << 11) | 20) & 0xFu; }
#define XB_SPIN(cond, bar) do { unsigned _sp = 0; while (cond) { __builtin_amdgcn_s_sleep(1); \
    if ((++_sp & 255u) == 0u) { if (xb_ld(&(bar)[XB_TMO])) break; if (_sp > XB_SPIN_CAP) { atomicAdd(&(bar)[XB_TMO], 1u); break; } } } } while (0)

struct XcdBarrier {
    unsigned* bar; unsigned x;
    volatile LAS unsigned* st;
};

__device__ __forceinline__ XcdBarrier xcd_barrier_post(unsigned* bar, volatile LAS unsigned* st) {
    XcdBarrier b; b.bar = bar; b.x = xb_xcc_id(); b.st = st;
    if (threadIdx.x == 0) (void)xb_add(&bar[XB_XCNT(b.x)], 1u);
    return b;
}
__device__ __forceinline__ void xcd_barrier_complete(unsigned* bar, unsigned x, unsigned& nloc, unsigned& nx) {
    const unsigned G = gridDim.x * gridDim.y * gridDim.z;
    unsigned sum, cnt, mine, sp = 0u;
    for (;;) {
        sum = 0u; cnt = 0u; mine = 0u;
#pragma unroll
        for (unsigned j = 0; j < 16; ++j) { const unsigned c = xb_ld(&bar[XB_XCNT(j)]); sum += c; cnt += (c > 0u) ? 1u : 0u; mine = (j == x) ? c : mine; }
        if (sum == G) break;
        __builtin_amdgcn_s_sleep(1);
        if ((++sp & 255u) == 0u) { if (xb_ld(&bar[XB_TMO])) break; if (sp > XB_SPIN_CAP) { atomicAdd(&bar[XB_TMO], 1u); break; } }
    }
    nloc = mine > 0u ? mine : 1u; nx = cnt > 0u ? cnt : 1u;
}

__device__ __forceinline__ void xcd_barrier(const XcdBarrier& b) {
    asm volatile("s_waitcnt vmcnt(0)" ::: "memory");
    __syncthreads();
    if (threadIdx.x == 0) {
        unsigned* bar = b.bar;
        __builtin_amdgcn_s_waitcnt(0);
        unsigned nloc = b.st[0], nx = b.st[1];
        if (nloc == 0u) { xcd_barrier_complete(bar, b.x, nloc, nx); b.st[0] = nloc; b.st[1] = nx; }
        const unsigned old = xb_add(&bar[XB_XSUB(b.x)], 1u);
        const unsigned gen = old / nloc;
        if (old + 1u == (gen + 1u) * nloc) {
            __builtin_amdgcn_fence(__ATOMIC_RELEASE, "agent");
            asm volatile("s_waitcnt vmcnt(0)" ::: "memory");
            const unsigned og = xb_add(&bar[XB_TOP], 1u);
            const unsigned tg = og / nx;
            if (og + 1u == (tg + 1u) * nx) xb_add(&bar[XB_TOPGEN], 1u);
            else XB_SPIN(xb_ld(&bar[XB_TOPGEN]) == tg, bar);
            __builtin_amdgcn_fence(__ATOMIC_ACQUIRE, "agent");
            xb_add(&bar[XB_XGEN(b.x)], 1u);
            asm volatile("s_waitcnt vmcnt(0)" ::: "memory");
        } else {
            XB_SPIN(xb_ld(&bar[XB_XGEN(b.x)]) == gen, bar);
            __builtin_amdgcn_fence(__ATOMIC_ACQUIRE, "agent");
            asm volatile("s_waitcnt vmcnt(0)" ::: "memory");
        }
    }
    __syncthreads();
}


#ifndef PG8_SP2
#define PG8_SP2 true
#endif
struct Args { const float* in[22]; float* out; unsigned char* ws; int ph_lo, ph_hi; };
enum { I_XP = 0, I_XS, I_STSC, I_C1, I_C4, I_C16, I_STFFN, I_NMIX, I_NFFN, I_WIN, I_SCCW, I_WOUT, I_WQKV, I_QN, I_KN, I_WAO, I_RELB, I_WGATE, I_WUP, I_FCW, I_FCB, I_WDN };
__device__ __forceinline__ Ctx fresh(const Ctx& F0) {
    Ctx P = F0; int t; asm volatile("v_mbcnt_lo_u32_b32 %0, -1, 0\n\tv_mbcnt_hi_u32_b32 %0, -1, %0" : "=v"(t)); t += F0.wave * 64; P.tid = t; P.lane = t & 63; P.wave = __builtin_amdgcn_readfirstlane(t >> 6);
    long z = 0; int bb = F0.bid; asm volatile("" : "+s"(z), "+s"(bb)); P.bid = bb;
    P.ws = F0.ws + z; P.out = F0.out + z; P.in = F0.in + z; return P;
}
#define HN ((bf16*)(ws + WS_HN))
#define ZB ((bf16*)(ws + WS_ZB))
#define BGB ((bf16*)(ws + WS_BGB))
#define UB ((bf16*)(ws + WS_UB))
#define GB ((bf16*)(ws + WS_GB))
#define UPB ((bf16*)(ws + WS_UPB))
#define ACT ((bf16*)(ws + WS_ACT))
#define QP ((bf16*)(ws + WS_QP))
#define KP ((bf16*)(ws + WS_KP))
#define VP ((bf16*)(ws + WS_VP))
#define OUTG ((bf16*)(ws + WS_OUTG))
#define LSE ((float*)(ws + WS_LSE))
#define OB ((bf16*)(ws + WS_OB))
#define XSA ((float*)(ws + WS_XSA))
#define XSB ((float*)(ws + WS_XSB))
#define RAWA ((float*)(ws + WS_RAWA))
#define RAWO ((float*)(ws + WS_RAWO))
#define RAWGU ((float*)(ws + WS_RAWGU))
#define RAWDN ((float*)(ws + WS_RAWDN))
#define OS ((float*)(ws + WS_OS))
#define ASM ((bf16*)(ws + WS_ASM))
#define ASG ((bf16*)(ws + WS_ASG))
#define ADN ((bf16*)(ws + WS_ADN))
#define ZC ((float*)(ws + WS_ZC))
#define BGS ((float*)(ws + WS_BGS))
#define SSP(n) ((u64*)(ws + WS_SSP) + (size_t)(n) * M)
#define SSS(n) ((u64*)(ws + WS_SSS) + (n) * SB)
#define XS_IN(s) ((s) == 0 ? F.in[I_XS] : (((s) & 1) ? (const float*)XSA : (const float*)XSB))
#define XS_OUT(s) (((s) & 1) ? XSB : XSA)
#define XRES (F.out + O_YP)
__global__ void __launch_bounds__(NTHR, 2) mega_fwd(Args args) {
    extern __shared__ __attribute__((aligned(16))) unsigned char lds_raw[];
    cg::grid_group grid = cg::this_grid();
    Ctx F0;
    F0.lds = (LAS unsigned char*)lds_raw; F0.tid = threadIdx.x; F0.lane = F0.tid & 63; F0.wave = __builtin_amdgcn_readfirstlane(F0.tid >> 6); F0.G = gridDim.x; F0.bid = blockIdx.x;
    F0.in = args.in; F0.out = args.out; F0.ws = args.ws;
    constexpr int NPHASES = 23;
    const int lo = args.ph_lo, hi = args.ph_hi < NPHASES ? args.ph_hi : NPHASES; int ph = 0;
    if (F0.tid < 64) ((LAS unsigned*)(F0.lds + LDS_CTL_OFF))[F0.tid] = 0u;
    __syncthreads();
    const XcdBarrier xbar = xcd_barrier_post((unsigned*)args.ws, (volatile LAS unsigned*)(F0.lds + LDS_CTL_OFF));
#define PH_ON() (ph >= lo && ph < hi)
#define PH_CTX() const Ctx F = fresh(F0); unsigned char* ws = F.ws; (void)ws
#define PH_END() do { if (ph >= lo && ph + 1 < hi) { if (lo < 0) grid.sync(); else xcd_barrier(xbar); } ++ph; } while (0)

    if (PH_ON()) { PH_CTX(); prologue_phase(F); }
    PH_END();

#pragma unroll 1
    for (int i = 0; i < DEPTH; ++i) {
        const int j = i >> 1;
        if ((i & 1) == 0) {
            if (PH_ON()) { PH_CTX();
                { LoadBf16 la{ASM, 1024}; EpiSIn ep{SSS(2 * i), F.in[I_STSC] + (size_t)j * SB * 2 * DM, F.in[I_SCCW] + (size_t)j * 3 * DM, ZC, BGS, F.out + O_SSC + (size_t)j * SB * 2 * DM};
                  skinny_gemm(F, la, ep, (const bf16*)(ws + WS_WIN) + (size_t)j * 3072 * 1024, 3072, 1024, 64, F.G - 1 - F.bid, F.G); }
                pg8::Gemm g{HN, (const bf16*)(ws + WS_WIN) + (size_t)j * 3072 * 1024, M, 3072, 1024}; pg8::StaticOrder S; S.init(M, 3072, F.G, F.bid);
                preload_rtab(F, S, SSP(2 * i));
                EpiIn E{ZB, BGB, F.out + O_PSC + (size_t)j * NBATCH * 2 * DM, (const LAS float*)(F.lds + LDS_RTAB_OFF)};
                pg8::gemm_phase<EpiIn, pg8::StaticOrder, true, PG8_SP2>(F.lds, g, S, E, F.tid);
            }
            PH_END();
            if (PH_ON()) { PH_CTX();
                { LoadMulF32 la{BGS, ZC, 1024}; EpiSRes ep{XS_IN(2 * i), XS_OUT(2 * i), F.in[I_NFFN] + (size_t)i * DM, ASG, SSS(2 * i + 1), nullptr};
                  skinny_gemm(F, la, ep, (const bf16*)(ws + WS_WOUT) + (size_t)j * 1024 * 1024, 1024, 1024, 0, F.bid, 32); }
                conv_ew_phase(F, ZB, BGB, F.in[I_SCCW] + (size_t)j * 3 * DM, UB, F.bid - 32, F.G - 32);
            }
            PH_END();
        } else {
            if (PH_ON()) { PH_CTX();
                const int GQ = F.G == 256 ? 232 : ((F.G - 24) & ~7);
                { LoadBf16 la{ASM, 1024}; EpiSQKV ep{SSS(2 * i), RAWA};
                  skinny_gemm(F, la, ep, (const bf16*)(ws + WS_WQKV) + (size_t)j * QKVW * 1024, QKVW, 1024, 0, F.bid - (GQ - 8), F.G - (GQ - 8)); }
                pg8::Gemm g{HN, (const bf16*)(ws + WS_WQKV) + (size_t)j * QKVW * 1024, M, QKVW, 1024}; pg8::StaticOrder S; S.init(M, QKVW, GQ, F.bid);
                const float* qnp = F.in[I_QN] + (size_t)j * HD; const float* knp = F.in[I_KN] + (size_t)j * HD;
                EpiQKV E{QP, qnp, (long)(knp - qnp), F.out, j, (const LAS float*)(F.lds + LDS_RTAB_OFF)};
                if (F.bid < GQ) { preload_rtab(F, S, SSP(2 * i)); pg8::gemm_phase<EpiQKV, pg8::StaticOrder, true, PG8_SP2>(F.lds, g, S, E, F.tid); gemm_done(F, i); }
                copy_while(F, i, (unsigned)GQ);
            }
            PH_END();
            if (PH_ON()) { PH_CTX(); attn_phase(F, QP, KP, VP, OUTG, LSE); sample_attn_phase(F, j, RAWA, OS); }
            PH_END();
            if (PH_ON()) { PH_CTX();
                { LoadF32 la{OS, AW}; EpiSRes ep{XS_IN(2 * i), XS_OUT(2 * i), F.in[I_NFFN] + (size_t)i * DM, ASG, SSS(2 * i + 1), nullptr};
                  skinny_gemm(F, la, ep, (const bf16*)(ws + WS_WAO) + (size_t)j * 1024 * 512, 1024, 512, 0, F.bid, 32); }
                merge_phase(F, OUTG, LSE, OB, F.bid - 32, F.G - 32);
            }
            PH_END();
        }
        if (PH_ON()) { PH_CTX();
            pg8::Gemm g; g.M = M; g.N = 1024;
            if ((i & 1) == 0) { g.A = UB; g.Bt = (const bf16*)(ws + WS_WOUT) + (size_t)j * 1024 * 1024; g.K = 1024; }
            else { g.A = OB; g.Bt = (const bf16*)(ws + WS_WAO) + (size_t)j * 1024 * 512; g.K = 512; }
            pg8::StaticOrder S; S.init(M, 1024, F.G, F.bid);
            EpiRes E{i == 0 ? F.in[I_XP] : nullptr, HN, SSP(2 * i + 1), nullptr};
            pg8::gemm_phase<EpiRes, pg8::StaticOrder, false, PG8_SP2>(F.lds, g, S, E, F.tid);
        }
        PH_END();
        if (PH_ON()) { PH_CTX();
            const int GU = F.G == 256 ? 240 : ((F.G - 16) & ~7);
            { LoadBf16 la{ASG, 1024}; EpiSGU ep{SSS(2 * i + 1), F.in[I_STFFN] + (size_t)i * SB * 2 * DFF, F.in[I_FCW] + (size_t)i * 3 * DFF, F.in[I_FCB] + (size_t)i * DFF, ADN, F.out + O_SFFN + (size_t)i * SB * 2 * DFF};
              skinny_gemm(F, la, ep, (const bf16*)(ws + WS_WGU) + (size_t)i * 5632 * 1024, 5632, 1024, 176, F.bid - (GU - 32), F.G - (GU - 32));
              const int wk = F.bid - (GU - 32), nwk = F.G - (GU - 32);
              if (wk >= 0 && wk < 176 && F.tid == 0) { __threadfence(); __hip_atomic_fetch_add((unsigned*)ws + CW_SGU + 64 * i, (unsigned)((176 - wk + nwk - 1) / nwk), __ATOMIC_RELAXED, __HIP_MEMORY_SCOPE_AGENT); } }
            if (F.bid >= GU) {
                if (F.tid == 0) { unsigned sp = 0; while (__hip_atomic_load((unsigned*)ws + CW_SGU + 64 * i, __ATOMIC_RELAXED, __HIP_MEMORY_SCOPE_AGENT) < 176u && ++sp < (1u << 22)) __builtin_amdgcn_s_sleep(2); __threadfence(); }
                __syncthreads();
                const bool lastl = (i == DEPTH - 1); LoadBf16 la{ADN, DFF};
                EpiSRes ep{XS_IN(2 * i + 1), lastl ? nullptr : XS_OUT(2 * i + 1), F.in[I_NMIX] + (size_t)(lastl ? i : i + 1) * DM, lastl ? nullptr : ASM, SSS(lastl ? 7 : 2 * i + 2), lastl ? F.out + O_YS : nullptr};
                skinny_gemm(F, la, ep, (const bf16*)(ws + WS_WDN) + (size_t)i * 1024 * 2816, 1024, 2816, 0, F.bid - GU, F.G - GU); }
            pg8::Gemm g{HN, (const bf16*)(ws + WS_WGU) + (size_t)i * 5632 * 1024, M, 5632, 1024}; pg8::StaticOrder S; S.init(M, 5632, GU, F.bid);
            EpiGUF E{ACT, F.out + O_PFFN + (size_t)i * NBATCH * 2 * DFF, (const LAS float*)(F.lds + LDS_RTAB_OFF), F.in[I_FCW] + (size_t)i * 3 * DFF, F.in[I_FCB] + (size_t)i * DFF, (float*)(ws + WS_GH), (float*)(ws + WS_PRE), (float*)(ws + WS_UH), (LAS float*)(F.lds + LDS_HALO_OFF)};
            if (F.bid < GU) { preload_rtab(F, S, SSP(2 * i + 1)); pg8::gemm_phase<EpiGUF, pg8::StaticOrder, true, PG8_SP2>(F.lds, g, S, E, F.tid); gemm_done(F, 4 + i); }
            copy_while(F, 4 + i, (unsigned)GU);
        }
        PH_END();
        if (PH_ON()) { PH_CTX();
            pg8::Gemm g{ACT, (const bf16*)(ws + WS_WDN) + (size_t)i * 1024 * 2816, M, 1024, 2816}; pg8::StaticOrder S; S.init(M, 1024, F.G, F.bid);
            { pg8::Unit u0; if (S.next(0, u0)) ffn_fixup_panel(F, u0.pm, (const float*)(ws + WS_GH), (const float*)(ws + WS_PRE), (const float*)(ws + WS_UH), F.in[I_FCW] + (size_t)i * 3 * DFF, ACT); }
            const bool lastp = (i == DEPTH - 1);
            EpiRes E{nullptr, HN, SSP(lastp ? 7 : 2 * i + 2), lastp ? F.out + O_YP : nullptr};
            pg8::gemm_phase<EpiRes, pg8::StaticOrder, false, PG8_SP2>(F.lds, g, S, E, F.tid);
        }
        PH_END();
    }
    { const Ctx F = fresh(F0); copy_while(F, 0, ~0u); }
}

extern "C" void kernel_launch(void* const* d_in, const int* in_sizes, int n_in, void* d_out, int out_size, void* d_ws, size_t ws_size, hipStream_t stream) {
    static int grid = 0;
    if (grid == 0) {
        if (n_in != 22 || (size_t)out_size != O_END || ws_size < WS_END) { fprintf(stderr, "kernel_launch: unexpected problem geometry (n_in %d, out %d, ws %zu; need 22, %zu, >= %zu)\n", n_in, out_size, ws_size, (size_t)O_END, (size_t)WS_END); grid = -1; return; }
        int dev = 0, cus = 0, per_cu = 0;
        if (hipGetDevice(&dev) != hipSuccess || hipDeviceGetAttribute(&cus, hipDeviceAttributeMultiprocessorCount, dev) != hipSuccess) { fprintf(stderr, "kernel_launch: device query failed\n"); grid = -1; return; }
        if (hipFuncSetAttribute((const void*)mega_fwd, hipFuncAttributeMaxDynamicSharedMemorySize, LDS_BYTES) != hipSuccess) { fprintf(stderr, "kernel_launch: hipFuncSetAttribute failed\n"); grid = -1; return; }
        if (hipOccupancyMaxActiveBlocksPerMultiprocessor(&per_cu, (const void*)mega_fwd, NTHR, LDS_BYTES) != hipSuccess || per_cu < 1) { fprintf(stderr, "kernel_launch: occupancy query gave %d\n", per_cu); per_cu = 1; }
        (void)hipGetLastError();
        grid = cus * (per_cu > 1 ? 1 : per_cu);
    }
    if (grid < 0) return;
    if (hipMemsetAsync(d_ws, 0, 32768, stream) != hipSuccess) { fprintf(stderr, "kernel_launch: memset of the barrier words failed\n"); return; }
    Args a{};
    for (int i = 0; i < 22; ++i) a.in[i] = (const float*)d_in[i];
    a.out = (float*)d_out; a.ws = (unsigned char*)d_ws; a.ph_lo = 0; a.ph_hi = 1000;
#if defined(MK_PER_PHASE)
    for (int p = 0; p < 64; ++p) { a.ph_lo = p; a.ph_hi = p + 1; hipLaunchKernelGGL(mega_fwd, dim3(grid), dim3(NTHR), LDS_BYTES, stream, a); }
#else
    void* params[] = {&a};
    hipError_t e = hipLaunchCooperativeKernel((const void*)mega_fwd, dim3(grid), dim3(NTHR), params, LDS_BYTES, stream);
    if (e != hipSuccess) fprintf(stderr, "kernel_launch: cooperative launch failed: %s (grid %d)\n", hipGetErrorString(e), grid);
#endif
}
```

Baseline: 2.259 ms.

## Fuse short-conv elementwise into input GEMM epilogue and remove a grid phase

The conv-layer input projection epilogue (EpiInF) now applies the gated short convolution and the gating multiply directly, using a custom triplet tile order so each block sees the matching conv and gate tiles. It uses halo exchange through LDS plus a fixup panel in the next phase, which removes a separate conv elementwise phase (phases go from 23 to 21). The sample-path out-projection moves into the FFN phase behind an atomic-counter spin wait. The change also adds packed-vector SiLU with exp2/rcp, restructures the residual epilogue, double-buffers V fragment loads in attention, halves the cache-copy chunk size and exposes per-GEMM WGM knobs. The risks are extra cross-block synchronisation, halo-correctness fragility and changed load balance.

```diff
diff --git a/kernel.hip b/kernel.hip
--- a/kernel.hip
+++ b/kernel.hip
@@ -4,6 +4,7 @@
 #include <cstdint>
 #include <cmath>
 namespace cg = cooperative_groups;
+#pragma clang fp contract(fast)
 namespace pg8 {
 #define PG8_LAS __attribute__((address_space(3)))
 typedef unsigned short bf16_t;
@@ -20,19 +21,20 @@
 struct Gemm { const bf16_t* A; const bf16_t* Bt; int M, N, K; };
 
 struct StaticOrder {
-    int nM, nN, nwg, G, c;
-    __host__ __device__ __forceinline__ void init(int M, int N, int G_, int c_) { nM = M / BM; nN = N / BM; nwg = nM * nN; G = G_; c = c_; }
+    int nM, nN, nwg, G, c, wgm;
+    __host__ __device__ __forceinline__ void init(int M, int N, int G_, int c_, int wgm_ = WGM) { nM = M / BM; nN = N / BM; nwg = nM * nN; G = G_; c = c_; wgm = wgm_; }
     __host__ __device__ __forceinline__ bool next(int i, Unit& u) const {
         const long L = (long)i * G + c; if (L >= nwg) return false;
         int wgid = (int)L; { const int q = nwg / NXCD, r = nwg % NXCD, xcd = wgid % NXCD, off = wgid / NXCD; wgid = (xcd < r ? xcd * (q + 1) : r * (q + 1) + (xcd - r) * q) + off; }
-        const int nig = WGM * nN, gid = wgid / nig, fm = gid * WGM, gsz = (nM - fm) < WGM ? (nM - fm) : WGM;
+        const int nig = wgm * nN, gid = wgid / nig, fm = gid * wgm, gsz = (nM - fm) < wgm ? (nM - fm) : wgm;
         u.pm = fm + ((wgid % nig) % gsz); u.pn = (wgid % nig) / gsz; return true;
     }
     __device__ __forceinline__ void a_ready(const Unit&) const {}
     __device__ __forceinline__ void done(const Unit&) const {}
 };
 
-__device__ __forceinline__ unsigned cvt_pk_bf16(float lo, float hi) { unsigned r; asm volatile("v_cvt_pk_bf16_f32 %0, %1, %2" : "=v"(r) : "v"(lo), "v"(hi)); return r; }
+typedef float cvt_f32x2 __attribute__((ext_vector_type(2))); typedef __bf16 cvt_bf16x2 __attribute__((ext_vector_type(2)));
+__device__ __forceinline__ unsigned cvt_pk_bf16(float lo, float hi) { const cvt_f32x2 v = {lo, hi}; return __builtin_bit_cast(unsigned, __builtin_convertvector(v, cvt_bf16x2)); }
 
 template <class Epi, class Sched, bool ALIGN_EPI = false, bool SP2 = false>
 __device__ __forceinline__ void gemm_phase(PG8_LAS unsigned char* lds, const Gemm g, const Sched& S, const Epi& E, int tid_in) {
@@ -241,7 +243,19 @@
 __device__ __forceinline__ float max32(float v) { const auto r = __builtin_amdgcn_permlane32_swap(__float_as_uint(v), __float_as_uint(v), false, false); return fmaxf(__uint_as_float(r[0]), __uint_as_float(r[1])); }
 __device__ __forceinline__ float wave_sum(float v) { v += sx<1>(v); v += sx<2>(v); v += sx<4>(v); v += sx<8>(v); v += sx<16>(v); return add32(v); }
 __device__ __forceinline__ float wave_max(float v) { v = fmaxf(v, sx<1>(v)); v = fmaxf(v, sx<2>(v)); v = fmaxf(v, sx<4>(v)); v = fmaxf(v, sx<8>(v)); v = fmaxf(v, sx<16>(v)); return max32(v); }
+typedef float f32x2 __attribute__((ext_vector_type(2)));
+__device__ __forceinline__ f32x2 pk_sub(f32x2 a, f32x2 b) { f32x2 r; asm("v_pk_add_f32 %0, %1, %2 neg_lo:[0,1] neg_hi:[0,1]" : "=v"(r) : "v"(a), "v"(b)); return r; }
 __device__ __forceinline__ float silu_f(float x) { return x / (1.0f + __expf(-x)); }
+__device__ __forceinline__ f32x2 pk_mul2(f32x2 a, f32x2 b) { f32x2 r; asm("v_pk_mul_f32 %0, %1, %2" : "=v"(r) : "v"(a), "v"(b)); return r; }
+__device__ __forceinline__ f32x2 pk_add2(f32x2 a, f32x2 b) { f32x2 r; asm("v_pk_add_f32 %0, %1, %2" : "=v"(r) : "v"(a), "v"(b)); return r; }
+__device__ __forceinline__ f32x2 silu2(f32x2 x, f32x2 k2, f32x2 one2) {
+    const f32x2 t = x * k2; f32x2 e; e[0] = __builtin_amdgcn_exp2f(t[0]); e[1] = __builtin_amdgcn_exp2f(t[1]);
+    const f32x2 d = e + one2; f32x2 r; r[0] = __builtin_amdgcn_rcpf(d[0]); r[1] = __builtin_amdgcn_rcpf(d[1]);
+    return x * r; }
+__device__ __forceinline__ f32x4 silu4(f32x4 x) {
+    const f32x2 k2 = (f32x2){-1.4426950408889634f, -1.4426950408889634f}, one2 = (f32x2){1.f, 1.f};
+    const f32x2 lo = silu2(__builtin_shufflevector(x, x, 0, 1), k2, one2), hi = silu2(__builtin_shufflevector(x, x, 2, 3), k2, one2);
+    return (f32x4){lo[0], lo[1], hi[0], hi[1]}; }
 __device__ __forceinline__ float silu_fast(float x) { return x * __builtin_amdgcn_rcpf(1.0f + __expf(-x)); }
 __device__ __forceinline__ int t5_bucket(int dist) {
     if (dist < 16) return dist;
@@ -295,8 +309,9 @@
         for (int q = 0; q < UNR; ++q) if (i0 + q * NTHR < hi) __builtin_nontemporal_store(v[q], (f32x4*)dst + e[q]); }
 }
 constexpr long CP_T1 = 64l * 127 * 256, CP_T4 = 64l * 511 * 256, CP_T16 = 64l * 2047 * 256, CP_TOT = CP_T1 + CP_T4 + CP_T16;
-constexpr long CP_CH = 16384;
+constexpr long CP_CH = 8192;
 constexpr int CP_NCH = (int)((CP_TOT + CP_CH - 1) / CP_CH);
+constexpr int CW_SOUT = 4608;
 constexpr int CW_SGU = 4224;
 constexpr int CW_CPNEXT = 3584, CW_DONE = 3648;
 __device__ __forceinline__ void copy_chunk(const Ctx& F, int c) {
@@ -389,7 +404,7 @@
         ((float*)(F.ws + WS_BIAS))[e] = (jj >= 0 && jj <= 128) ? F.in[16][t5_bucket((1 << (2 * g)) * jj) * 24 + g * 8 + h] : NEGF; }
 }
 
-__device__ __forceinline__ void preload_rtab(const Ctx& F, const pg8::StaticOrder& S, const u64* ssp) {
+template <class SCH> __device__ __forceinline__ void preload_rtab(const Ctx& F, const SCH& S, const u64* ssp) {
     LAS float* rt = (LAS float*)(F.lds + LDS_RTAB_OFF);
     if (F.tid < 256) { u64 v[6]; bool ok[6];
 #pragma unroll
@@ -433,32 +448,43 @@
     const float* xin32; bf16* xb; u64* ss_next; float* yout;
     __device__ __forceinline__ void operator()(const f32x4 (&acc)[2][2][4][2], const Unit& u, int wr, int wc, int fr, int fq, int ui) const {
         const int row0 = u.pm * 256 + wr * 64 + fr, col0 = u.pn * 256 + wc * 32 + 8 * fq;
-#pragma unroll
-        for (int ai = 0; ai < 2; ++ai) {
-            f32x4 x[4][2][2];
-            if (xin32) {
+        if (xin32) {
+#pragma unroll
+            for (int ai = 0; ai < 2; ++ai) {
+                f32x4 x[4][2][2];
 #pragma unroll
                 for (int m = 0; m < 4; ++m)
 #pragma unroll
                     for (int bj = 0; bj < 2; ++bj) { const float* p = xin32 + (size_t)(row0 + ai * 128 + m * 16) * DM + col0 + bj * 128; x[m][bj][0] = __builtin_nontemporal_load((const f32x4*)p); x[m][bj][1] = __builtin_nontemporal_load((const f32x4*)(p + 4)); }
-            } else { u32x4 w[4][2];
+#pragma unroll
+                for (int m = 0; m < 4; ++m) { const int row = row0 + ai * 128 + m * 16; const size_t off = (size_t)row * DM + col0; float ss = 0.f;
+#pragma unroll
+                    for (int bj = 0; bj < 2; ++bj) { const f32x4 x0 = x[m][bj][0] + acc[ai][bj][m][0], x1 = x[m][bj][1] + acc[ai][bj][m][1];
+                        *(u32x4*)(xb + off + bj * 128) = pack8(x0, x1);
+                        ss += (x0[0] * x0[0] + x0[1] * x0[1]) + (x0[2] * x0[2] + x0[3] * x0[3]) + (x1[0] * x1[0] + x1[1] * x1[1]) + (x1[2] * x1[2] + x1[3] * x1[3]); }
+                    ss += sx<16>(ss); ss = add32(ss); if (fq == 0) atomicAdd(ss_next + row, ss_fix(ss)); }
+                asm volatile("" ::: "memory"); }
+        } else {
+            u32x4 w[2][4][2];
+#pragma unroll
+            for (int ai = 0; ai < 2; ++ai)
 #pragma unroll
                 for (int m = 0; m < 4; ++m)
 #pragma unroll
-                    for (int bj = 0; bj < 2; ++bj) w[m][bj] = *(const u32x4*)(xb + (size_t)(row0 + ai * 128 + m * 16) * DM + col0 + bj * 128);
-#pragma unroll
-                for (int m = 0; m < 4; ++m)
-#pragma unroll
-                    for (int bj = 0; bj < 2; ++bj) { const u32x4 q = w[m][bj]; x[m][bj][0] = (f32x4){bflo(q.x), bfhi(q.x), bflo(q.y), bfhi(q.y)}; x[m][bj][1] = (f32x4){bflo(q.z), bfhi(q.z), bflo(q.w), bfhi(q.w)}; } }
-#pragma unroll
-            for (int m = 0; m < 4; ++m) { const int row = row0 + ai * 128 + m * 16; const size_t off = (size_t)row * DM + col0; float ss = 0.f;
-#pragma unroll
-                for (int bj = 0; bj < 2; ++bj) { const f32x4 x0 = x[m][bj][0] + acc[ai][bj][m][0], x1 = x[m][bj][1] + acc[ai][bj][m][1];
-                    if (yout) { __builtin_nontemporal_store(x0, (f32x4*)(yout + off + bj * 128)); __builtin_nontemporal_store(x1, (f32x4*)(yout + off + bj * 128 + 4)); }
-                    else { *(u32x4*)(xb + off + bj * 128) = pack8(x0, x1);
-                        ss += (x0[0] * x0[0] + x0[1] * x0[1]) + (x0[2] * x0[2] + x0[3] * x0[3]) + (x1[0] * x1[0] + x1[1] * x1[1]) + (x1[2] * x1[2] + x1[3] * x1[3]); } }
-                if (!yout) { ss += sx<16>(ss); ss = add32(ss); if (fq == 0) atomicAdd(ss_next + row, ss_fix(ss)); } }
-            asm volatile("" ::: "memory"); }
+                    for (int bj = 0; bj < 2; ++bj) w[ai][m][bj] = *(const u32x4*)(xb + (size_t)(row0 + ai * 128 + m * 16) * DM + col0 + bj * 128);
+#pragma unroll
+            for (int ai = 0; ai < 2; ++ai) {
+#pragma unroll
+                for (int m = 0; m < 4; ++m) { const int row = row0 + ai * 128 + m * 16; const size_t off = (size_t)row * DM + col0; float ss = 0.f;
+#pragma unroll
+                    for (int bj = 0; bj < 2; ++bj) { const u32x4 q = w[ai][m][bj];
+                        const f32x4 x0 = (f32x4){bflo(q.x), bfhi(q.x), bflo(q.y), bfhi(q.y)} + acc[ai][bj][m][0], x1 = (f32x4){bflo(q.z), bfhi(q.z), bflo(q.w), bfhi(q.w)} + acc[ai][bj][m][1];
+                        if (yout) { __builtin_nontemporal_store(x0, (f32x4*)(yout + off + bj * 128)); __builtin_nontemporal_store(x1, (f32x4*)(yout + off + bj * 128 + 4)); }
+                        else { *(u32x4*)(xb + off + bj * 128) = pack8(x0, x1);
+                            ss += (x0[0] * x0[0] + x0[1] * x0[1]) + (x0[2] * x0[2] + x0[3] * x0[3]) + (x1[0] * x1[0] + x1[1] * x1[1]) + (x1[2] * x1[2] + x1[3] * x1[3]); } }
+                    if (!yout) { ss += sx<16>(ss); ss = add32(ss); if (fq == 0) atomicAdd(ss_next + row, ss_fix(ss)); } }
+                asm volatile("" ::: "memory"); }
+        }
     }
 };
 struct EpiGU {
@@ -568,15 +594,15 @@
                 h63[n] = have ? r63 : (f32x4){0.f, 0.f, 0.f, 0.f}; h62[n] = have ? r62 : (f32x4){0.f, 0.f, 0.f, 0.f}; }
             f32x4 o[4][2], pr0[2], pr1[2];
 #pragma unroll
-            for (int n = 0; n < 2; ++n)
-#pragma unroll
-                for (int e = 0; e < 4; ++e) {
-                    const float g0 = G[ai][0][n][e], g1 = G[ai][1][n][e], g2 = G[ai][2][n][e], g3 = G[ai][3][n][e];
-                    const float s3 = dpp_shr1(h63[n][e], g3), s2 = dpp_shr1(h62[n][e], g2);
-                    const float a = w0[n][e], b = w1[n][e], c = w2[n][e], d = bb[n][e];
-                    const float p0 = a * s2 + b * s3 + c * g0 + d, p1 = a * s3 + b * g0 + c * g1 + d, p2 = a * g0 + b * g1 + c * g2 + d, p3 = a * g1 + b * g2 + c * g3 + d;
-                    pr0[n][e] = p0; pr1[n][e] = p1;
-                    o[0][n][e] = silu_fast(p0) * U[ai][0][n][e]; o[1][n][e] = silu_fast(p1) * U[ai][1][n][e]; o[2][n][e] = silu_fast(p2) * U[ai][2][n][e]; o[3][n][e] = silu_fast(p3) * U[ai][3][n][e]; }
+            for (int n = 0; n < 2; ++n) {
+                const f32x4 g0 = G[ai][0][n], g1 = G[ai][1][n], g2 = G[ai][2][n], g3 = G[ai][3][n];
+                f32x4 s3, s2;
+#pragma unroll
+                for (int e = 0; e < 4; ++e) { s3[e] = dpp_shr1(h63[n][e], g3[e]); s2[e] = dpp_shr1(h62[n][e], g2[e]); }
+                const f32x4 a = w0[n], b = w1[n], c = w2[n], d = bb[n];
+                const f32x4 p0 = a * s2 + (b * s3 + (c * g0 + d)), p1 = a * s3 + (b * g0 + (c * g1 + d)), p2 = a * g0 + (b * g1 + (c * g2 + d)), p3 = a * g1 + (b * g2 + (c * g3 + d));
+                pr0[n] = p0; pr1[n] = p1;
+                o[0][n] = silu4(p0) * U[ai][0][n]; o[1][n] = silu4(p1) * U[ai][1][n]; o[2][n] = silu4(p2) * U[ai][2][n]; o[3][n] = silu4(p3) * U[ai][3][n]; }
 #pragma unroll
             for (int m = 0; m < 4; ++m) *(u32x4*)(ACT + (size_t)(row0 + ai * 128 + m) * DFF + ch) = pack8(o[m][0], o[m][1]);
             if (ai == 0 && wr == 0 && fr == 0) {
@@ -600,6 +626,103 @@
             for (int q = 0; q < 4; ++q) { oa[q] = silu_f(xa[q]) * ua[q]; ob[q] = silu_f(xb[q]) * ub[q]; }
             *(u32x4*)(ACT + (size_t)(pm * 256 + rr) * DFF + c) = pack8(oa, ob); }
     }
+    asm volatile("s_waitcnt vmcnt(0)" ::: "memory"); __syncthreads();
+}
+
+struct TripletOrder {
+    int G, c;
+    __device__ __forceinline__ void init(int G_, int c_) { G = G_; c = c_; }
+    __device__ __forceinline__ bool next(int i, Unit& u) const {
+        const int T = c + (i / 3) * G, k = i % 3; if (T >= 256) return false;
+        const int xcd = T & 7, loc = T >> 3, cgp = loc & 3;
+        u.pm = xcd * 8 + (loc >> 2); u.pn = k < 2 ? 2 * cgp + k : 8 + cgp; return true; }
+    __device__ __forceinline__ void a_ready(const Unit&) const {}
+    __device__ __forceinline__ void done(const Unit&) const {}
+};
+struct EpiInF {
+    static constexpr bool PERM = true, AFTER_DRAIN = false, APERM = true;
+    bf16* CB; bf16* UBo; float* psc; const LAS float* rt; const float* cw; float* ZH; float* PREC; float* BGH; LAS float* halo;
+    __device__ __forceinline__ void operator()(const f32x4 (&acc)[2][2][4][2], const Unit& u, int wr, int wc, int fr, int fq, int ui) const {
+        const int row0 = u.pm * 256 + wr * 64 + 4 * fr;
+        if (u.pn < 8) {
+            const int ch = u.pn * 128 + wc * 32 + 8 * fq;
+            f32x4 w0[2], w1[2], w2[2];
+#pragma unroll
+            for (int n = 0; n < 2; ++n) { w0[n] = *(const f32x4*)(cw + ch + 4 * n); w1[n] = *(const f32x4*)(cw + DM + ch + 4 * n); w2[n] = *(const f32x4*)(cw + 2 * DM + ch + 4 * n); }
+            f32x4 Z[2][4][2];
+#pragma unroll
+            for (int ai = 0; ai < 2; ++ai)
+#pragma unroll
+                for (int m = 0; m < 4; ++m) { const float r = rt[ui * 256 + wr * 64 + 4 * fr + ai * 128 + m], r2 = r * r;
+#pragma unroll
+                    for (int n = 0; n < 2; ++n) Z[ai][m][n] = (acc[ai][0][m][n] * acc[ai][1][m][n]) * r2; }
+            if (fr == 15) {
+#pragma unroll
+                for (int ai = 0; ai < 2; ++ai)
+#pragma unroll
+                    for (int q = 0; q < 2; ++q)
+#pragma unroll
+                        for (int n = 0; n < 2; ++n) *(LAS f32x4*)(halo + ((((ai * 2 + wr) * 4 + wc) * 4 + fq) * 2 + q) * 8 + 4 * n) = Z[ai][2 + q][n];
+                if (wr == 1) {
+#pragma unroll
+                    for (int q = 0; q < 2; ++q) { float* gp = ZH + ((size_t)u.pm * 2 + q) * DM + ch; *(f32x4*)gp = Z[1][2 + q][0]; *(f32x4*)(gp + 4) = Z[1][2 + q][1];
+                        if ((u.pm & 15) == 15) { float* p = psc + ((size_t)(u.pm >> 4) * 2 + q) * DM + ch; *(f32x4*)p = Z[1][2 + q][0]; *(f32x4*)(p + 4) = Z[1][2 + q][1]; } } } }
+            asm volatile("s_waitcnt lgkmcnt(0)" ::: "memory"); __builtin_amdgcn_s_barrier(); asm volatile("" ::: "memory");
+#pragma unroll
+            for (int ai = 0; ai < 2; ++ai) {
+                f32x4 h63[2], h62[2];
+                const bool have = (wr == 1) || (ai == 1);
+                const int sai = wr == 1 ? ai : 0, swr = wr == 1 ? 0 : 1;
+#pragma unroll
+                for (int n = 0; n < 2; ++n) { const LAS float* hp = halo + ((((sai * 2 + swr) * 4 + wc) * 4 + fq) * 2) * 8 + 4 * n;
+                    const f32x4 r63 = *(const LAS f32x4*)(hp + 8), r62 = *(const LAS f32x4*)(hp);
+                    h63[n] = have ? r63 : (f32x4){0.f, 0.f, 0.f, 0.f}; h62[n] = have ? r62 : (f32x4){0.f, 0.f, 0.f, 0.f}; }
+                f32x4 o[4][2];
+#pragma unroll
+                for (int n = 0; n < 2; ++n) {
+                    const f32x4 g0 = Z[ai][0][n], g1 = Z[ai][1][n], g2 = Z[ai][2][n], g3 = Z[ai][3][n];
+                    f32x4 s3, s2;
+#pragma unroll
+                    for (int e = 0; e < 4; ++e) { s3[e] = dpp_shr1(h63[n][e], g3[e]); s2[e] = dpp_shr1(h62[n][e], g2[e]); }
+                    const f32x4 a = w0[n], b = w1[n], c = w2[n];
+                    o[0][n] = a * s2 + (b * s3 + c * g0); o[1][n] = a * s3 + (b * g0 + c * g1); o[2][n] = a * g0 + (b * g1 + c * g2); o[3][n] = a * g1 + (b * g2 + c * g3); }
+#pragma unroll
+                for (int m = 0; m < 4; ++m) *(u32x4*)(CB + (size_t)(row0 + ai * 128 + m) * DM + ch) = pack8(o[m][0], o[m][1]);
+                if (ai == 0 && wr == 0 && fr == 0) {
+                    float* pp = PREC + ((size_t)u.pm * 2) * DM + ch; *(f32x4*)pp = o[0][0]; *(f32x4*)(pp + 4) = o[0][1]; *(f32x4*)(pp + DM) = o[1][0]; *(f32x4*)(pp + DM + 4) = o[1][1]; }
+            }
+        } else {
+            const int cb0 = (u.pn - 8) * 256 + wc * 32 + 8 * fq;
+            asm volatile("s_waitcnt vmcnt(0)" ::: "memory");
+#pragma unroll
+            for (int ai = 0; ai < 2; ++ai) {
+                u32x4 cv[4][2];
+#pragma unroll
+                for (int m = 0; m < 4; ++m)
+#pragma unroll
+                    for (int bj = 0; bj < 2; ++bj) cv[m][bj] = *(const u32x4*)(CB + (size_t)(row0 + ai * 128 + m) * DM + cb0 + bj * 128);
+#pragma unroll
+                for (int m = 0; m < 4; ++m) { const float r = rt[ui * 256 + wr * 64 + 4 * fr + ai * 128 + m];
+#pragma unroll
+                    for (int bj = 0; bj < 2; ++bj) { const u32x4 q = cv[m][bj];
+                        const f32x4 b0 = acc[ai][bj][m][0] * r, b1 = acc[ai][bj][m][1] * r;
+                        const f32x4 c0 = (f32x4){bflo(q.x), bfhi(q.x), bflo(q.y), bfhi(q.y)}, c1 = (f32x4){bflo(q.z), bfhi(q.z), bflo(q.w), bfhi(q.w)};
+                        *(u32x4*)(UBo + (size_t)(row0 + ai * 128 + m) * DM + cb0 + bj * 128) = pack8(b0 * c0, b1 * c1);
+                        if (ai == 0 && wr == 0 && fr == 0 && m < 2) { float* bp = BGH + ((size_t)u.pm * 2 + m) * DM + cb0 + bj * 128; *(f32x4*)bp = b0; *(f32x4*)(bp + 4) = b1; } } }
+            }
+        }
+    }
+};
+__device__ __forceinline__ void sc_fixup_panel(const Ctx& F, int pm, const float* ZH, const float* PREC, const float* BGH, const float* cw, bf16* UBo) {
+    if ((pm & 15) != 0 && F.tid < 256) { const int rr = F.tid >> 7, c = (F.tid & 127) * 8;
+        const float* pp = PREC + ((size_t)pm * 2 + rr) * DM + c; const float* bp = BGH + ((size_t)pm * 2 + rr) * DM + c;
+        const float* g0 = ZH + ((size_t)(pm - 1) * 2 + 0) * DM + c; const float* g1 = ZH + ((size_t)(pm - 1) * 2 + 1) * DM + c;
+        const f32x4 pa = *(const f32x4*)pp, pb = *(const f32x4*)(pp + 4), ba = *(const f32x4*)bp, bb = *(const f32x4*)(bp + 4), ga = *(const f32x4*)g1, gb = *(const f32x4*)(g1 + 4);
+        const f32x4 ha = *(const f32x4*)g0, hb = *(const f32x4*)(g0 + 4);
+        const f32x4 w0a = *(const f32x4*)(cw + c), w0b = *(const f32x4*)(cw + c + 4), w1a = *(const f32x4*)(cw + DM + c), w1b = *(const f32x4*)(cw + DM + c + 4);
+        f32x4 xa = pa + w0a * ga, xb = pb + w0b * gb;
+        if (rr == 0) { xa = pa + w0a * ha + w1a * ga; xb = pb + w0b * hb + w1b * gb; }
+        *(u32x4*)(UBo + (size_t)(pm * 256 + rr) * DM + c) = pack8(ba * xa, bb * xb); }
     asm volatile("s_waitcnt vmcnt(0)" ::: "memory"); __syncthreads();
 }
 
@@ -690,6 +813,7 @@
 __device__ __forceinline__ void attn_phase(const Ctx& F, const bf16* QP, const bf16* KP, const bf16* VP, bf16* OUTG, float* LSE) {
     LAS float* tab = (LAS float*)(F.lds + LDS_TAB);
     const int lane = F.lane, qi = lane & 15, grp = lane >> 4;
+    const int x3 = qi + 141 - 4 * grp, tcopy = (x3 & 3) * 160, xb4 = x3 & ~3;
     u32x4 kr[6], vr[6]; bf16x8 qnx[2][2]; float tabv = 0.f;
     const float* biasw = (const float*)(F.ws + WS_BIAS);
     if (F.bid < 1536) { const AttnItem t0 = attn_decode(F.bid); attn_issue(t0, KP, VP, F.tid, kr, vr, QP, biasw, qnx, tabv); }
@@ -700,7 +824,9 @@
 #pragma unroll
         for (int q = 0; q < 6; ++q) { const int idx = F.tid + q * NTHR, r = idx >> 3, ch = idx & 7;
             *(LAS u32x4*)(F.lds + r * KV_ROWB + ch * 16) = kr[q]; *(LAS u32x4*)(F.lds + LDS_VS + r * KV_ROWB + ch * 16) = vr[q]; }
-        if (F.tid < 160) tab[F.tid] = tabv * 1.4426950408889634f;
+        if (F.tid < 160) { const float tv = tabv * 1.4426950408889634f;
+#pragma unroll
+            for (int cc = 0; cc < 4; ++cc) if (F.tid >= cc) tab[cc * 160 + F.tid - cc] = tv; }
         __syncthreads();
         bf16x8 qfa[2][2];
 #pragma unroll
@@ -718,48 +844,55 @@
                 f32x4 z = (f32x4){0.f, 0.f, 0.f, 0.f};
                 z = __builtin_amdgcn_mfma_f32_16x16x32_bf16(k0, qf0, z, 0, 0, 0);
                 s[kb] = __builtin_amdgcn_mfma_f32_16x16x32_bf16(k1, qf1, z, 0, 0, 0); }
-            float bv[9][4];
+            const LAS unsigned char* vbase = F.lds + LDS_VS + (16 * qt + 4 * grp + (qi >> 2)) * KV_ROWB + (qi & 3) * 8;
+            bf16x8 vfa[4], vfb[4];
+#pragma unroll
+            for (int d = 0; d < 4; ++d) { const s16x4 lo_ = vtr(vbase + d * 32), hi_ = vtr(vbase + 16 * KV_ROWB + d * 32); vfa[d] = (bf16x8){lo_[0], lo_[1], lo_[2], lo_[3], hi_[0], hi_[1], hi_[2], hi_[3]}; }
+            f32x4 bv[9];
 #pragma unroll
             for (int kb = 0; kb < 9; ++kb)
-#pragma unroll
-                for (int r = 0; r < 4; ++r) bv[kb][r] = tab[qi + 144 - (16 * kb + 4 * grp + r)];
+                { const f32x4 t4 = *(const LAS f32x4*)(tab + tcopy + (xb4 - 16 * kb)); bv[kb] = (f32x4){t4[3], t4[2], t4[1], t4[0]}; }
             float mx = -3.0e38f;
-#pragma unroll
-            for (int kb = 0; kb < 9; ++kb)
-#pragma unroll
-                for (int r = 0; r < 4; ++r) s[kb][r] = fmaf(s[kb][r], 0.125f * 1.4426950408889634f, bv[kb][r]);
+            { const float kc = 0.125f * 1.4426950408889634f; const f32x4 kc4 = (f32x4){kc, kc, kc, kc};
+#pragma unroll
+              for (int kb = 0; kb < 9; ++kb) s[kb] = s[kb] * kc4 + bv[kb]; }
             { const float limf = c == 0 ? (float)(128 - 16 * qt - 4 * grp) : -1.0e9f;
-#pragma unroll
-              for (int kb = 0; kb < 9; ++kb)
-#pragma unroll
-                  for (int r = 0; r < 4; ++r) s[kb][r] = fmaf(__builtin_amdgcn_fmed3f(limf - (float)(16 * kb + r), 0.f, 1.f), NEGF, s[kb][r]); }
+              float ngv = NEGF; asm volatile("" : "+v"(ngv)); const f32x4 neg4 = (f32x4){ngv, ngv, ngv, ngv};
+#pragma unroll
+              for (int kb = 0; kb < 9; ++kb) { f32x4 t;
+#pragma unroll
+                  for (int r = 0; r < 4; ++r) t[r] = __builtin_amdgcn_fmed3f(limf - (float)(16 * kb + r), 0.f, 1.f);
+                  s[kb] = t * neg4 + s[kb]; } }
 #pragma unroll
             for (int kb = 0; kb < 9; ++kb) mx = fmaxf(mx, fmaxf(fmaxf(s[kb][0], s[kb][1]), fmaxf(s[kb][2], s[kb][3])));
             mx = fmaxf(mx, sx<16>(mx)); mx = max32(mx);
-            float sum = 0.f;
-#pragma unroll
-            for (int kb = 0; kb < 9; ++kb)
-#pragma unroll
-                for (int r = 0; r < 4; ++r) { const float p = __builtin_amdgcn_exp2f(s[kb][r] - mx); s[kb][r] = p; sum += p; }
+            f32x4 sum4 = (f32x4){0.f, 0.f, 0.f, 0.f}; const f32x2 mx2 = (f32x2){mx, mx};
+#pragma unroll
+            for (int kb = 0; kb < 9; ++kb) { const f32x2 dl = __builtin_shufflevector(s[kb], s[kb], 0, 1) - mx2, dh = __builtin_shufflevector(s[kb], s[kb], 2, 3) - mx2; const f32x4 dlt = (f32x4){dl[0], dl[1], dh[0], dh[1]}; f32x4 p;
+#pragma unroll
+                for (int r = 0; r < 4; ++r) p[r] = __builtin_amdgcn_exp2f(dlt[r]);
+                s[kb] = p; sum4 += p; }
+            float sum = (sum4[0] + sum4[1]) + (sum4[2] + sum4[3]);
             sum += sx<16>(sum); sum = add32(sum);
             f32x4 o[4];
 #pragma unroll
             for (int d = 0; d < 4; ++d) o[d] = (f32x4){0.f, 0.f, 0.f, 0.f};
-            const LAS unsigned char* vbase = F.lds + LDS_VS + (16 * qt + 4 * grp + (qi >> 2)) * KV_ROWB + (qi & 3) * 8;
+#define ATT_LOADV(kk_, arr_) do { _Pragma("unroll") for (int d = 0; d < 4; ++d) { \
+                const s16x4 lo_ = vtr(vbase + (32 * (kk_)) * KV_ROWB + d * 32), hi_ = (kk_) < 4 ? vtr(vbase + (32 * (kk_) + 16) * KV_ROWB + d * 32) : lo_;   \
+                arr_[d] = (bf16x8){lo_[0], lo_[1], lo_[2], lo_[3], hi_[0], hi_[1], hi_[2], hi_[3]}; } } while (0)
 #pragma unroll
             for (int kk = 0; kk < 5; ++kk) {
                 u32x4 pw; pw.x = cvtpk(s[2 * kk][0], s[2 * kk][1]); pw.y = cvtpk(s[2 * kk][2], s[2 * kk][3]);
                 if (kk < 4) { pw.z = cvtpk(s[2 * kk + 1 < 9 ? 2 * kk + 1 : 8][0], s[2 * kk + 1 < 9 ? 2 * kk + 1 : 8][1]); pw.w = cvtpk(s[2 * kk + 1 < 9 ? 2 * kk + 1 : 8][2], s[2 * kk + 1 < 9 ? 2 * kk + 1 : 8][3]); }
                 else { pw.z = 0u; pw.w = 0u; }
                 const bf16x8 pf = __builtin_bit_cast(bf16x8, pw);
-                const int hi_rows = kk < 4 ? 16 : 0;
-                bf16x8 vf[4];
-#pragma unroll
-                for (int d = 0; d < 4; ++d) {
-                    const s16x4 lo = vtr(vbase + (32 * kk) * KV_ROWB + d * 32), hi = vtr(vbase + (32 * kk + hi_rows) * KV_ROWB + d * 32);
-                    vf[d] = (bf16x8){lo[0], lo[1], lo[2], lo[3], hi[0], hi[1], hi[2], hi[3]}; }
-#pragma unroll
-                for (int d = 0; d < 4; ++d) o[d] = __builtin_amdgcn_mfma_f32_16x16x32_bf16(vf[d], pf, o[d], 0, 0, 0); }
+                if ((kk & 1) == 0) { if (kk < 4) ATT_LOADV(kk + 1, vfb);
+#pragma unroll
+                    for (int d = 0; d < 4; ++d) o[d] = __builtin_amdgcn_mfma_f32_16x16x32_bf16(vfa[d], pf, o[d], 0, 0, 0); }
+                else { ATT_LOADV(kk + 1, vfa);
+#pragma unroll
+                    for (int d = 0; d < 4; ++d) o[d] = __builtin_amdgcn_mfma_f32_16x16x32_bf16(vfb[d], pf, o[d], 0, 0, 0); } }
+#undef ATT_LOADV
             const float inv = 1.0f / sum;
             const size_t token = (size_t)b * SEQ + (size_t)tq * dil + res;
             bf16* op = OUTG + ((size_t)g * M + token) * AW + h * HD + 4 * grp;
@@ -977,6 +1110,21 @@
 }
 
 
+#ifndef WGM_IN
+#define WGM_IN 8
+#endif
+#ifndef WGM_QKV
+#define WGM_QKV 8
+#endif
+#ifndef WGM_GU
+#define WGM_GU 8
+#endif
+#ifndef WGM_MIX
+#define WGM_MIX 8
+#endif
+#ifndef WGM_DN
+#define WGM_DN 8
+#endif
 #ifndef PG8_SP2
 #define PG8_SP2 true
 #endif
@@ -1023,7 +1171,7 @@
     Ctx F0;
     F0.lds = (LAS unsigned char*)lds_raw; F0.tid = threadIdx.x; F0.lane = F0.tid & 63; F0.wave = __builtin_amdgcn_readfirstlane(F0.tid >> 6); F0.G = gridDim.x; F0.bid = blockIdx.x;
     F0.in = args.in; F0.out = args.out; F0.ws = args.ws;
-    constexpr int NPHASES = 23;
+    constexpr int NPHASES = 21;
     const int lo = args.ph_lo, hi = args.ph_hi < NPHASES ? args.ph_hi : NPHASES; int ph = 0;
     if (F0.tid < 64) ((LAS unsigned*)(F0.lds + LDS_CTL_OFF))[F0.tid] = 0u;
     __syncthreads();
@@ -1042,16 +1190,10 @@
             if (PH_ON()) { PH_CTX();
                 { LoadBf16 la{ASM, 1024}; EpiSIn ep{SSS(2 * i), F.in[I_STSC] + (size_t)j * SB * 2 * DM, F.in[I_SCCW] + (size_t)j * 3 * DM, ZC, BGS, F.out + O_SSC + (size_t)j * SB * 2 * DM};
                   skinny_gemm(F, la, ep, (const bf16*)(ws + WS_WIN) + (size_t)j * 3072 * 1024, 3072, 1024, 64, F.G - 1 - F.bid, F.G); }
-                pg8::Gemm g{HN, (const bf16*)(ws + WS_WIN) + (size_t)j * 3072 * 1024, M, 3072, 1024}; pg8::StaticOrder S; S.init(M, 3072, F.G, F.bid);
+                pg8::Gemm g{HN, (const bf16*)(ws + WS_WIN) + (size_t)j * 3072 * 1024, M, 3072, 1024}; TripletOrder S; S.init(F.G, F.bid);
                 preload_rtab(F, S, SSP(2 * i));
-                EpiIn E{ZB, BGB, F.out + O_PSC + (size_t)j * NBATCH * 2 * DM, (const LAS float*)(F.lds + LDS_RTAB_OFF)};
-                pg8::gemm_phase<EpiIn, pg8::StaticOrder, true, PG8_SP2>(F.lds, g, S, E, F.tid);
-            }
-            PH_END();
-            if (PH_ON()) { PH_CTX();
-                { LoadMulF32 la{BGS, ZC, 1024}; EpiSRes ep{XS_IN(2 * i), XS_OUT(2 * i), F.in[I_NFFN] + (size_t)i * DM, ASG, SSS(2 * i + 1), nullptr};
-                  skinny_gemm(F, la, ep, (const bf16*)(ws + WS_WOUT) + (size_t)j * 1024 * 1024, 1024, 1024, 0, F.bid, 32); }
-                conv_ew_phase(F, ZB, BGB, F.in[I_SCCW] + (size_t)j * 3 * DM, UB, F.bid - 32, F.G - 32);
+                EpiInF E{ZB, UB, F.out + O_PSC + (size_t)j * NBATCH * 2 * DM, (const LAS float*)(F.lds + LDS_RTAB_OFF), F.in[I_SCCW] + (size_t)j * 3 * DM, (float*)(ws + WS_GH), (float*)(ws + WS_PRE), (float*)(ws + WS_UH), (LAS float*)(F.lds + LDS_HALO_OFF)};
+                pg8::gemm_phase<EpiInF, TripletOrder, true, PG8_SP2>(F.lds, g, S, E, F.tid);
             }
             PH_END();
         } else {
@@ -1059,7 +1201,7 @@
                 const int GQ = F.G == 256 ? 232 : ((F.G - 24) & ~7);
                 { LoadBf16 la{ASM, 1024}; EpiSQKV ep{SSS(2 * i), RAWA};
                   skinny_gemm(F, la, ep, (const bf16*)(ws + WS_WQKV) + (size_t)j * QKVW * 1024, QKVW, 1024, 0, F.bid - (GQ - 8), F.G - (GQ - 8)); }
-                pg8::Gemm g{HN, (const bf16*)(ws + WS_WQKV) + (size_t)j * QKVW * 1024, M, QKVW, 1024}; pg8::StaticOrder S; S.init(M, QKVW, GQ, F.bid);
+                pg8::Gemm g{HN, (const bf16*)(ws + WS_WQKV) + (size_t)j * QKVW * 1024, M, QKVW, 1024}; pg8::StaticOrder S; S.init(M, QKVW, GQ, F.bid, WGM_QKV);
                 const float* qnp = F.in[I_QN] + (size_t)j * HD; const float* knp = F.in[I_KN] + (size_t)j * HD;
                 EpiQKV E{QP, qnp, (long)(knp - qnp), F.out, j, (const LAS float*)(F.lds + LDS_RTAB_OFF)};
                 if (F.bid < GQ) { preload_rtab(F, S, SSP(2 * i)); pg8::gemm_phase<EpiQKV, pg8::StaticOrder, true, PG8_SP2>(F.lds, g, S, E, F.tid); gemm_done(F, i); }
@@ -1079,13 +1221,23 @@
             pg8::Gemm g; g.M = M; g.N = 1024;
             if ((i & 1) == 0) { g.A = UB; g.Bt = (const bf16*)(ws + WS_WOUT) + (size_t)j * 1024 * 1024; g.K = 1024; }
             else { g.A = OB; g.Bt = (const bf16*)(ws + WS_WAO) + (size_t)j * 1024 * 512; g.K = 512; }
-            pg8::StaticOrder S; S.init(M, 1024, F.G, F.bid);
+            pg8::StaticOrder S; S.init(M, 1024, F.G, F.bid, WGM_MIX);
+            if ((i & 1) == 0) {
+                pg8::Unit u0; if (S.next(0, u0)) sc_fixup_panel(F, u0.pm, (const float*)(ws + WS_GH), (const float*)(ws + WS_PRE), (const float*)(ws + WS_UH), F.in[I_SCCW] + (size_t)j * 3 * DM, UB); }
             EpiRes E{i == 0 ? F.in[I_XP] : nullptr, HN, SSP(2 * i + 1), nullptr};
             pg8::gemm_phase<EpiRes, pg8::StaticOrder, false, PG8_SP2>(F.lds, g, S, E, F.tid);
         }
         PH_END();
         if (PH_ON()) { PH_CTX();
             const int GU = F.G == 256 ? 240 : ((F.G - 16) & ~7);
+            if ((i & 1) == 0) {
+                const int wk = F.bid - (GU - 32);
+                { LoadMulF32 la{BGS, ZC, 1024}; EpiSRes ep{XS_IN(2 * i), XS_OUT(2 * i), F.in[I_NFFN] + (size_t)i * DM, ASG, SSS(2 * i + 1), nullptr};
+                  skinny_gemm(F, la, ep, (const bf16*)(ws + WS_WOUT) + (size_t)j * 1024 * 1024, 1024, 1024, 0, wk, 32); }
+                if (wk >= 0) {
+                    if (F.tid == 0) { if (wk < 32) { __threadfence(); __hip_atomic_fetch_add((unsigned*)ws + CW_SOUT + 64 * i, 1u, __ATOMIC_RELAXED, __HIP_MEMORY_SCOPE_AGENT); }
+                        unsigned sp = 0; while (__hip_atomic_load((unsigned*)ws + CW_SOUT + 64 * i, __ATOMIC_RELAXED, __HIP_MEMORY_SCOPE_AGENT) < 32u && ++sp < (1u << 22)) __builtin_amdgcn_s_sleep(2); __threadfence(); }
+                    __syncthreads(); } }
             { LoadBf16 la{ASG, 1024}; EpiSGU ep{SSS(2 * i + 1), F.in[I_STFFN] + (size_t)i * SB * 2 * DFF, F.in[I_FCW] + (size_t)i * 3 * DFF, F.in[I_FCB] + (size_t)i * DFF, ADN, F.out + O_SFFN + (size_t)i * SB * 2 * DFF};
               skinny_gemm(F, la, ep, (const bf16*)(ws + WS_WGU) + (size_t)i * 5632 * 1024, 5632, 1024, 176, F.bid - (GU - 32), F.G - (GU - 32));
               const int wk = F.bid - (GU - 32), nwk = F.G - (GU - 32);
@@ -1096,14 +1248,14 @@
                 const bool lastl = (i == DEPTH - 1); LoadBf16 la{ADN, DFF};
                 EpiSRes ep{XS_IN(2 * i + 1), lastl ? nullptr : XS_OUT(2 * i + 1), F.in[I_NMIX] + (size_t)(lastl ? i : i + 1) * DM, lastl ? nullptr : ASM, SSS(lastl ? 7 : 2 * i + 2), lastl ? F.out + O_YS : nullptr};
                 skinny_gemm(F, la, ep, (const bf16*)(ws + WS_WDN) + (size_t)i * 1024 * 2816, 1024, 2816, 0, F.bid - GU, F.G - GU); }
-            pg8::Gemm g{HN, (const bf16*)(ws + WS_WGU) + (size_t)i * 5632 * 1024, M, 5632, 1024}; pg8::StaticOrder S; S.init(M, 5632, GU, F.bid);
+            pg8::Gemm g{HN, (const bf16*)(ws + WS_WGU) + (size_t)i * 5632 * 1024, M, 5632, 1024}; pg8::StaticOrder S; S.init(M, 5632, GU, F.bid, WGM_GU);
             EpiGUF E{ACT, F.out + O_PFFN + (size_t)i * NBATCH * 2 * DFF, (const LAS float*)(F.lds + LDS_RTAB_OFF), F.in[I_FCW] + (size_t)i * 3 * DFF, F.in[I_FCB] + (size_t)i * DFF, (float*)(ws + WS_GH), (float*)(ws + WS_PRE), (float*)(ws + WS_UH), (LAS float*)(F.lds + LDS_HALO_OFF)};
             if (F.bid < GU) { preload_rtab(F, S, SSP(2 * i + 1)); pg8::gemm_phase<EpiGUF, pg8::StaticOrder, true, PG8_SP2>(F.lds, g, S, E, F.tid); gemm_done(F, 4 + i); }
             copy_while(F, 4 + i, (unsigned)GU);
         }
         PH_END();
         if (PH_ON()) { PH_CTX();
-            pg8::Gemm g{ACT, (const bf16*)(ws + WS_WDN) + (size_t)i * 1024 * 2816, M, 1024, 2816}; pg8::StaticOrder S; S.init(M, 1024, F.G, F.bid);
+            pg8::Gemm g{ACT, (const bf16*)(ws + WS_WDN) + (size_t)i * 1024 * 2816, M, 1024, 2816}; pg8::StaticOrder S; S.init(M, 1024, F.G, F.bid, WGM_DN);
             { pg8::Unit u0; if (S.next(0, u0)) ffn_fixup_panel(F, u0.pm, (const float*)(ws + WS_GH), (const float*)(ws + WS_PRE), (const float*)(ws + WS_UH), F.in[I_FCW] + (size_t)i * 3 * DFF, ACT); }
             const bool lastp = (i == DEPTH - 1);
             EpiRes E{nullptr, HN, SSP(lastp ? 7 : 2 * i + 2), lastp ? F.out + O_YP : nullptr};
```

Result: faster. 2.166 ms (-4.1%).
